# Optimization experiments

Measured on AMD Instinct MI355X. Metric: run time of the kernel, lower is better.

The kernel has to match this reference:

```python
"""Two-layer hybrid streaming-encoder trunk, chunk-causal with CHUNK = 64 frames.

Inputs : x   (BATCH, SEQ, D_MODEL) float32 residual stream
         mem (BATCH, MEM_TOKENS, D_MODEL) float32 memory tokens
         plus per-layer weights (stacked over layers of the same type).
Output : (BATCH, SEQ, D_MODEL).

Even layers: one combined input projection split into two head groups,
  A = chunked band attention (own chunk + 8 previous) with clipped relative-position bias,
  B = multi-head latent attention (low-rank q / kv latents, decoupled rotary key);
  head outputs concatenated -> one output projection.
Odd layers: one combined input projection split into
  C = DSA sparse attention (lightning indexer, top-k gathered keys, rotary),
  D = forgetting attention (cumulative log forget-gate bias);
  head outputs concatenated -> one output projection.
Every layer: mixer -> memory cross-attention (4 heads) -> PEER product-key expert FFN,
each sub-layer followed by DeepNorm post-LayerNorm  x <- LN(alpha * x + f(x)).
"""
import jax, jax.numpy as jnp
from jax import lax
import numpy as np

D_MODEL = 4096
BATCH = 2
SEQ = 4096
DEPTH = 2

CHUNK = 64
Q_BLOCK = 128
HEAD_DIM = 128
N_MIX_HEADS = D_MODEL // HEAD_DIM
A_HEADS = N_MIX_HEADS // 2
LEFT_CHUNKS = 8
BAND = (LEFT_CHUNKS + 1) * CHUNK
REL_CLIP = 256
B_HEADS = N_MIX_HEADS // 2
MLA_Q_LORA = 1536
MLA_KV_LORA = 512
MLA_NOPE = 128
MLA_ROPE = 64
MLA_V = 128
C_HEADS = N_MIX_HEADS // 2
C_KV_HEADS = 4
IDX_HEADS = 32
IDX_HD = 64
DSA_TOPK_MAX = 256
D_HEADS = N_MIX_HEADS // 2
FOX_FORGET_BIAS = 2.0
MEM_TOKENS = 256
MEM_HEADS = 4
MEM_HD = 128
PEER_HEADS = 8
PEER_DKEY = 256
N_KEYS = 128
N_EXPERTS = N_KEYS * N_KEYS
PEER_TOPK = 16
PEER_BLOCK = 64
ROPE_THETA = 10000.0
LN_EPS = 1e-5
RMS_EPS = 1e-6
DEEPNORM_ALPHA = (2 * DEPTH) ** 0.25
DEEPNORM_BETA = (8 * DEPTH) ** -0.25
N_EVEN = (DEPTH + 1) // 2
N_ODD = DEPTH // 2

A_W = A_HEADS * HEAD_DIM
AB_SPLITS = [A_W, A_W, A_W, MLA_Q_LORA, MLA_KV_LORA, MLA_ROPE]
AB_IN_COLS = sum(AB_SPLITS)
AB_MIX = A_HEADS * HEAD_DIM + B_HEADS * MLA_V
C_QW = C_HEADS * HEAD_DIM
C_KW = C_KV_HEADS * HEAD_DIM
D_W = D_HEADS * HEAD_DIM
CD_SPLITS = [C_QW, C_KW, C_KW, IDX_HEADS * IDX_HD, IDX_HD, IDX_HEADS, D_W, D_W, D_W, D_HEADS]
CD_IN_COLS = sum(CD_SPLITS)
CD_MIX = C_QW + D_W
MEM_W = MEM_HEADS * MEM_HD


def split_cols(h, sizes):
    offs = [int(o) for o in np.cumsum(sizes)[:-1]]
    return jnp.split(h, offs, axis=-1)


def layer_norm(x, g, b):
    xf = x.astype(jnp.float32)
    xc = xf - jnp.mean(xf, -1, keepdims=True)
    var = jnp.mean(xc * xc, -1, keepdims=True)
    return (xc * lax.rsqrt(var + LN_EPS) * g + b).astype(x.dtype)


def rms_norm(x, g):
    xf = x.astype(jnp.float32)
    return (xf * lax.rsqrt(jnp.mean(xf * xf, -1, keepdims=True) + RMS_EPS) * g).astype(x.dtype)


def rope(x):
    S, dim = x.shape[1], x.shape[-1]
    half = dim // 2
    inv = ROPE_THETA ** (-jnp.arange(half, dtype=jnp.float32) * 2.0 / dim)
    ang = jnp.arange(S, dtype=jnp.float32)[:, None] * inv[None, :]
    cos = jnp.cos(ang)[None, :, None, :]
    sin = jnp.sin(ang)[None, :, None, :]
    xf = x.astype(jnp.float32)
    x1, x2 = xf[..., :half], xf[..., half:]
    return jnp.concatenate([x1 * cos - x2 * sin, x2 * cos + x1 * sin], -1).astype(x.dtype)


def swept_attention(q, k, v, frame_causal, log_decay_cum=None):
    B, S, H, dk = q.shape
    scale = dk ** -0.5
    kpos = jnp.arange(S)
    ct = None if log_decay_cum is None else jnp.swapaxes(log_decay_cum, 1, 2)

    def block(i):
        start = i * Q_BLOCK
        qb = lax.dynamic_slice_in_dim(q, start, Q_BLOCK, axis=1)
        qpos = start + jnp.arange(Q_BLOCK)
        s = jnp.einsum('bqhd,bkhd->bhqk', qb, k, preferred_element_type=jnp.float32) * scale
        if frame_causal:
            mask = kpos[None, :] <= qpos[:, None]
        else:
            mask = (kpos[None, :] // CHUNK) <= (qpos[:, None] // CHUNK)
        if ct is not None:
            cq = lax.dynamic_slice_in_dim(ct, start, Q_BLOCK, axis=2)
            s = s + cq[..., :, None] - ct[:, :, None, :]
        p = jax.nn.softmax(jnp.where(mask, s, -jnp.inf), axis=-1)
        return jnp.einsum('bhqk,bkhd->bqhd', p.astype(v.dtype), v)

    out = lax.map(block, jnp.arange(S // Q_BLOCK))
    return jnp.swapaxes(out, 0, 1).reshape(B, S, H, v.shape[-1])


def chunk_band_attention(q, k, v, rel_bias):
    B, S, H, d = q.shape
    pad = LEFT_CHUNKS * CHUNK
    kp = jnp.pad(k, ((0, 0), (pad, 0), (0, 0), (0, 0)))
    vp = jnp.pad(v, ((0, 0), (pad, 0), (0, 0), (0, 0)))
    rel = jnp.arange(CHUNK)[:, None] + pad - jnp.arange(BAND)[None, :]
    bias = rel_bias[:, jnp.clip(rel, -REL_CLIP, REL_CLIP) + REL_CLIP].astype(jnp.float32)
    scale = d ** -0.5

    def block(c):
        qb = lax.dynamic_slice_in_dim(q, c * CHUNK, CHUNK, axis=1)
        kb = lax.dynamic_slice_in_dim(kp, c * CHUNK, BAND, axis=1)
        vb = lax.dynamic_slice_in_dim(vp, c * CHUNK, BAND, axis=1)
        s = jnp.einsum('bqhd,bkhd->bhqk', qb, kb, preferred_element_type=jnp.float32) * scale + bias
        valid = (c * CHUNK - pad + jnp.arange(BAND)) >= 0
        p = jax.nn.softmax(jnp.where(valid, s, -jnp.inf), axis=-1)
        return jnp.einsum('bhqk,bkhd->bqhd', p.astype(vb.dtype), vb)

    out = lax.map(block, jnp.arange(S // CHUNK))
    return jnp.swapaxes(out, 0, 1).reshape(B, S, H, d)


def dsa_attention(q, k, v, qi, ki, wi):
    B, S, H, d = q.shape
    G = k.shape[2]
    R = H // G
    topk = min(DSA_TOPK_MAX, S // 4)
    scale = d ** -0.5
    kchunk = jnp.arange(S) // CHUNK
    wi = wi.astype(jnp.float32) * IDX_HEADS ** -0.5
    gather = jax.vmap(lambda t, ii: t[ii])

    def block(i):
        start = i * Q_BLOCK
        qb = lax.dynamic_slice_in_dim(q, start, Q_BLOCK, axis=1)
        qib = lax.dynamic_slice_in_dim(qi, start, Q_BLOCK, axis=1)
        wib = lax.dynamic_slice_in_dim(wi, start, Q_BLOCK, axis=1)
        qchunk = (start + jnp.arange(Q_BLOCK)) // CHUNK
        idx_logit = jnp.einsum('bqhd,bkd->bqhk', qib, ki, preferred_element_type=jnp.float32) * IDX_HD ** -0.5
        score = jnp.einsum('bqh,bqhk->bqk', wib, jax.nn.relu(idx_logit))
        admissible = kchunk[None, :] <= qchunk[:, None]
        _, sel = lax.top_k(jnp.where(admissible, score, -jnp.inf), topk)
        sel_ok = kchunk[sel] <= qchunk[None, :, None]
        k_sel = gather(k, sel)
        v_sel = gather(v, sel)
        s = jnp.einsum('bqgrd,bqkgd->bqgrk', qb.reshape(B, Q_BLOCK, G, R, d), k_sel,
                       preferred_element_type=jnp.float32) * scale
        p = jax.nn.softmax(jnp.where(sel_ok[:, :, None, None, :], s, -jnp.inf), axis=-1)
        o = jnp.einsum('bqgrk,bqkgd->bqgrd', p.astype(v.dtype), v_sel)
        return o.reshape(B, Q_BLOCK, H, d)

    out = lax.map(block, jnp.arange(S // Q_BLOCK))
    return jnp.swapaxes(out, 0, 1).reshape(B, S, H, d)


def mixer_ab(x, w_in, rel_bias, q_norm, w_uq, kv_norm, w_ukv, w_out):
    B, S, _ = x.shape
    qa, ka, va, cq, ckv, kr = split_cols(x @ w_in, AB_SPLITS)
    oa = chunk_band_attention(qa.reshape(B, S, A_HEADS, HEAD_DIM), ka.reshape(B, S, A_HEADS, HEAD_DIM),
                              va.reshape(B, S, A_HEADS, HEAD_DIM), rel_bias)
    qb = (rms_norm(cq, q_norm) @ w_uq).reshape(B, S, B_HEADS, MLA_NOPE + MLA_ROPE)
    qb = jnp.concatenate([qb[..., :MLA_NOPE], rope(qb[..., MLA_NOPE:])], -1)
    kv = (rms_norm(ckv, kv_norm) @ w_ukv).reshape(B, S, B_HEADS, MLA_NOPE + MLA_V)
    k_rope = jnp.broadcast_to(rope(kr[:, :, None, :]), (B, S, B_HEADS, MLA_ROPE))
    kb = jnp.concatenate([kv[..., :MLA_NOPE], k_rope], -1)
    ob = swept_attention(qb, kb, kv[..., MLA_NOPE:], frame_causal=False)
    o = jnp.concatenate([oa.reshape(B, S, -1), ob.reshape(B, S, -1)], -1)
    return o @ w_out


def mixer_cd(x, w_in, forget_bias, w_out):
    B, S, _ = x.shape
    qc, kc, vc, qi, ki, wi, qd, kd, vd, fd = split_cols(x @ w_in, CD_SPLITS)
    oc = dsa_attention(rope(qc.reshape(B, S, C_HEADS, HEAD_DIM)),
                       rope(kc.reshape(B, S, C_KV_HEADS, HEAD_DIM)),
                       vc.reshape(B, S, C_KV_HEADS, HEAD_DIM),
                       rope(qi.reshape(B, S, IDX_HEADS, IDX_HD)),
                       rope(ki[:, :, None, :])[:, :, 0, :],
                       wi)
    log_f = jax.nn.log_sigmoid(fd.astype(jnp.float32) + forget_bias.astype(jnp.float32))
    cum = lax.cumsum(log_f, axis=1)
    od = swept_attention(qd.reshape(B, S, D_HEADS, HEAD_DIM), kd.reshape(B, S, D_HEADS, HEAD_DIM),
                         vd.reshape(B, S, D_HEADS, HEAD_DIM), frame_causal=True, log_decay_cum=cum)
    o = jnp.concatenate([oc.reshape(B, S, -1), od.reshape(B, S, -1)], -1)
    return o @ w_out


def memory_cross_attention(x, mem, w_q, w_kv, w_o):
    B, S, _ = x.shape
    M = mem.shape[1]
    q = (x @ w_q).reshape(B, S, MEM_HEADS, MEM_HD)
    kv = (mem @ w_kv).reshape(B, M, 2, MEM_HEADS, MEM_HD)
    s = jnp.einsum('bshd,bmhd->bhsm', q, kv[:, :, 0], preferred_element_type=jnp.float32) * MEM_HD ** -0.5
    p = jax.nn.softmax(s, axis=-1)
    o = jnp.einsum('bhsm,bmhd->bshd', p.astype(kv.dtype), kv[:, :, 1])
    return o.reshape(B, S, MEM_W) @ w_o


def peer_ffn(x, w_q, sub_keys, u_tab, v_tab):
    B, S, D = x.shape
    q = (x @ w_q).reshape(B, S, PEER_HEADS, 2, PEER_DKEY // 2)
    s = jnp.einsum('bshpd,hpnd->bshpn', q, sub_keys, preferred_element_type=jnp.float32)
    top_s, top_i = lax.top_k(s, PEER_TOPK)
    cand_s = (top_s[..., 0, :, None] + top_s[..., 1, None, :]).reshape(B, S, PEER_HEADS, PEER_TOPK * PEER_TOPK)
    cand_i = (top_i[..., 0, :, None] * N_KEYS + top_i[..., 1, None, :]).reshape(B, S, PEER_HEADS, PEER_TOPK * PEER_TOPK)
    best_s, best_j = lax.top_k(cand_s, PEER_TOPK)
    idx = jnp.take_along_axis(cand_i, best_j, axis=-1)
    gate = jax.nn.softmax(best_s, axis=-1)
    nb = (B * S) // PEER_BLOCK
    hk = PEER_HEADS * PEER_TOPK
    xs = (x.reshape(nb, PEER_BLOCK, D), idx.reshape(nb, PEER_BLOCK, hk), gate.reshape(nb, PEER_BLOCK, hk))

    def block(args):
        xb, ib, gb = args
        act = jax.nn.gelu(jnp.einsum('tkd,td->tk', u_tab[ib], xb, preferred_element_type=jnp.float32),
                          approximate=False)
        return jnp.einsum('tk,tkd->td', (gb * act).astype(v_tab.dtype), v_tab[ib])

    return lax.map(block, xs).reshape(B, S, D)


def setup_inputs(seed: int = 0) -> dict:
    key = jax.random.key(seed)
    ks = iter(jax.random.split(key, 24))

    def nrm(shape, scale):
        return jax.random.normal(next(ks), shape, jnp.float32) * scale

    L = DEPTH
    return {
        'x': nrm((BATCH, SEQ, D_MODEL), 1.0),
        'mem': nrm((BATCH, MEM_TOKENS, D_MODEL), 1.0),
        'ab_w_in': nrm((N_EVEN, D_MODEL, AB_IN_COLS), D_MODEL ** -0.5),
        'a_rel_bias': nrm((N_EVEN, A_HEADS, 2 * REL_CLIP + 1), 0.5),
        'b_q_norm': 1.0 + nrm((N_EVEN, MLA_Q_LORA), 0.02),
        'b_w_uq': nrm((N_EVEN, MLA_Q_LORA, B_HEADS * (MLA_NOPE + MLA_ROPE)), MLA_Q_LORA ** -0.5),
        'b_kv_norm': 1.0 + nrm((N_EVEN, MLA_KV_LORA), 0.02),
        'b_w_ukv': nrm((N_EVEN, MLA_KV_LORA, B_HEADS * (MLA_NOPE + MLA_V)), MLA_KV_LORA ** -0.5),
        'ab_w_out': nrm((N_EVEN, AB_MIX, D_MODEL), AB_MIX ** -0.5 * DEEPNORM_BETA),
        'cd_w_in': nrm((N_ODD, D_MODEL, CD_IN_COLS), D_MODEL ** -0.5),
        'd_forget_bias': FOX_FORGET_BIAS + nrm((N_ODD, D_HEADS), 0.1),
        'cd_w_out': nrm((N_ODD, CD_MIX, D_MODEL), CD_MIX ** -0.5 * DEEPNORM_BETA),
        'mem_w_q': nrm((L, D_MODEL, MEM_W), D_MODEL ** -0.5),
        'mem_w_kv': nrm((L, D_MODEL, 2 * MEM_W), D_MODEL ** -0.5),
        'mem_w_o': nrm((L, MEM_W, D_MODEL), MEM_W ** -0.5 * DEEPNORM_BETA),
        'peer_w_q': nrm((L, D_MODEL, PEER_HEADS * PEER_DKEY), D_MODEL ** -0.5),
        'peer_sub_keys': nrm((L, PEER_HEADS, 2, N_KEYS, PEER_DKEY // 2), (PEER_DKEY // 2) ** -0.5),
        'peer_u': nrm((L, N_EXPERTS, D_MODEL), D_MODEL ** -0.5),
        'peer_v': nrm((L, N_EXPERTS, D_MODEL), DEEPNORM_BETA * PEER_HEADS ** -0.5),
        'ln_g': 1.0 + nrm((L, 3, D_MODEL), 0.02),
        'ln_b': nrm((L, 3, D_MODEL), 0.02),
    }


def reference(x, mem, ab_w_in, a_rel_bias, b_q_norm, b_w_uq, b_kv_norm, b_w_ukv, ab_w_out,
              cd_w_in, d_forget_bias, cd_w_out, mem_w_q, mem_w_kv, mem_w_o,
              peer_w_q, peer_sub_keys, peer_u, peer_v, ln_g, ln_b):
    h = x
    for layer in range(DEPTH):
        j = layer // 2
        if layer % 2 == 0:
            y = mixer_ab(h, ab_w_in[j], a_rel_bias[j], b_q_norm[j], b_w_uq[j], b_kv_norm[j], b_w_ukv[j], ab_w_out[j])
        else:
            y = mixer_cd(h, cd_w_in[j], d_forget_bias[j], cd_w_out[j])
        h = layer_norm(DEEPNORM_ALPHA * h + y, ln_g[layer, 0], ln_b[layer, 0])
        y = memory_cross_attention(h, mem, mem_w_q[layer], mem_w_kv[layer], mem_w_o[layer])
        h = layer_norm(DEEPNORM_ALPHA * h + y, ln_g[layer, 1], ln_b[layer, 1])
        y = peer_ffn(h, peer_w_q[layer], peer_sub_keys[layer], peer_u[layer], peer_v[layer])
        h = layer_norm(DEEPNORM_ALPHA * h + y, ln_g[layer, 2], ln_b[layer, 2])
    return h
```

## Files before the change

kernel.hip:

```cpp
#include <hip/hip_runtime.h>
#include <cstdio>
#include <cstdint>

#define GAS __attribute__((address_space(1)))
#define LAS __attribute__((address_space(3)))
typedef unsigned short bf16_t;
typedef short bf16x8 __attribute__((ext_vector_type(8)));
typedef float f32x4 __attribute__((ext_vector_type(4)));
typedef float f32x16 __attribute__((ext_vector_type(16)));
typedef unsigned u32x4 __attribute__((ext_vector_type(4)));
typedef unsigned u32x2 __attribute__((ext_vector_type(2)));
typedef float f32x2 __attribute__((ext_vector_type(2)));

#ifndef PROBE_DUP
#define PROBE_DUP -1
#endif
#ifndef MK_PER_PHASE
#define MK_PER_PHASE 0
#endif

constexpr int NB = 2, SEQ = 4096, T = NB * SEQ, DM = 4096;
constexpr int AB_COLS = 8256, AB_MAIN = 8192, AB_PAD = 8448;
constexpr int CD_COLS = 11376, CD_MAIN = 11264, CD_PAD = 11520;
constexpr float ALPHA = 1.4142135623730951f;
constexpr float LN_EPS = 1e-5f, RMS_EPS = 1e-6f;
constexpr int NPHASE = 29;

constexpr size_t MiB = 1ull << 20;
constexpr size_t WS_CTL = 0, CTL_BYTES = 1 * MiB;
constexpr size_t WS_ROPE128 = 1 * MiB;
constexpr size_t WS_ROPE64 = 3 * MiB;
constexpr size_t WS_RSQ = 4 * MiB;
constexpr size_t WS_RSKV = 4 * MiB + 65536;
constexpr size_t WS_CUM = 5 * MiB;
constexpr size_t WS_LOGF = 5 * MiB + 524288;
constexpr size_t WS_KR = 6 * MiB;
constexpr size_t WS_KI = 7 * MiB;
constexpr size_t WS_WI = 8 * MiB;
constexpr size_t WS_KVM = 9 * MiB;
constexpr size_t WS_MEMB = 11 * MiB;
constexpr size_t WS_MASK = 15 * MiB;
constexpr size_t WS_PIDX = 19 * MiB;
constexpr size_t WS_PGATE = 23 * MiB;
constexpr size_t WS_MEMQ = 27 * MiB;
constexpr size_t WS_MEMO = 35 * MiB;
constexpr size_t WS_SMALL = 43 * MiB;
constexpr size_t WS_W_AB_IN = 64 * MiB;
constexpr size_t WS_W_UQ = 130 * MiB;
constexpr size_t WS_W_UKV = 139 * MiB;
constexpr size_t WS_W_AB_OUT = 143 * MiB;
constexpr size_t WS_W_CD_IN = 175 * MiB;
constexpr size_t WS_W_CD_OUT = 265 * MiB;
constexpr size_t WS_W_MEM_Q = 297 * MiB;
constexpr size_t WS_W_MEM_KV = 305 * MiB;
constexpr size_t WS_W_MEM_O = 321 * MiB;
constexpr size_t WS_W_PEER = 329 * MiB;
constexpr size_t WS_U8 = 361 * MiB;
constexpr size_t WS_V8 = 489 * MiB;
constexpr size_t WS_USC = 48 * MiB;
constexpr size_t WS_VSC = 48 * MiB + 262144;
constexpr size_t WS_XB = 873 * MiB;
constexpr size_t WS_HF = 937 * MiB;
constexpr size_t WS_RES = 1065 * MiB;
constexpr size_t WS_PROJ = 1193 * MiB;
constexpr size_t WS_PSCORE = WS_PROJ;
constexpr size_t WS_ATT = 1369 * MiB;
constexpr size_t WS_QB = 1433 * MiB;
constexpr size_t WS_KVB = 1481 * MiB;
constexpr size_t WS_SCORE = 1433 * MiB;
constexpr size_t WS_MQP = 1561 * MiB;
constexpr size_t WS_END = 1625 * MiB;

constexpr int LDS_BYTES = 147456;
constexpr int LDS_MISC = 140 * 1024;

#define LDS_WAIT() asm volatile("s_waitcnt lgkmcnt(0)" ::: "memory")
__device__ __forceinline__ float bf2f(bf16_t b) { return __uint_as_float(((unsigned)b) << 16); }
__device__ __forceinline__ unsigned f2bf(float f) { unsigned u = __float_as_uint(f); return (u + 0x7fffu + ((u >> 16) & 1u)) >> 16; }
__device__ __forceinline__ unsigned pk2(float lo, float hi) { return f2bf(lo) | (f2bf(hi) << 16); }
__device__ __forceinline__ float wave_sum(float v) {
#pragma unroll
    for (int o = 1; o < 64; o <<= 1) v += __shfl_xor(v, o);
    return v;
}
__device__ __forceinline__ float wave_max(float v) {
#pragma unroll
    for (int o = 1; o < 64; o <<= 1) v = fmaxf(v, __shfl_xor(v, o));
    return v;
}
__device__ __forceinline__ int wave_sum_i(int v) {
#pragma unroll
    for (int o = 1; o < 64; o <<= 1) v += __shfl_xor(v, o);
    return v;
}

#define XB_TMO      128
#define XB_XCNT(j)  (256  + 64 * (j))
#define XB_XSUB(j)  (1280 + 64 * (j))
#define XB_XGEN(j)  (2304 + 64 * (j))
#define XB_TOP      3328
#define XB_TOPGEN   3392
#define XCD_BAR_WORDS 3456
#define XB_SPIN_CAP (1u << 22)

__device__ __forceinline__ unsigned xb_ld(unsigned* p)              { return __hip_atomic_load(p, __ATOMIC_RELAXED, __HIP_MEMORY_SCOPE_AGENT); }
__device__ __forceinline__ unsigned xb_add(unsigned* p, unsigned v) { return __hip_atomic_fetch_add(p, v, __ATOMIC_RELAXED, __HIP_MEMORY_SCOPE_AGENT); }
__device__ __forceinline__ unsigned xb_xcc_id() { return (unsigned)__builtin_amdgcn_s_getreg((3 << 11) | 20) & 0xFu; }
#define XB_SPIN(cond, bar) do { unsigned _sp = 0; while (cond) { __builtin_amdgcn_s_sleep(1); \
    if ((++_sp & 255u) == 0u) { if (xb_ld(&(bar)[XB_TMO])) break; if (_sp > XB_SPIN_CAP) { atomicAdd(&(bar)[XB_TMO], 1u); break; } } } } while (0)

struct XcdBarrier { unsigned* bar; unsigned x; volatile LAS unsigned* st; };

__device__ __forceinline__ XcdBarrier xcd_barrier_post(unsigned* bar, volatile LAS unsigned* st) {
    XcdBarrier b; b.bar = bar; b.x = xb_xcc_id(); b.st = st;
    if (threadIdx.x == 0) (void)xb_add(&bar[XB_XCNT(b.x)], 1u);
    return b;
}
__device__ __forceinline__ void xcd_barrier_complete(unsigned* bar, unsigned x, unsigned& nloc, unsigned& nx) {
    const unsigned G = gridDim.x * gridDim.y * gridDim.z;
    unsigned sum, cnt, mine, sp = 0u;
    for (;;) {
        sum = 0u; cnt = 0u; mine = 0u;
#pragma unroll
        for (unsigned j = 0; j < 16; ++j) { const unsigned c = xb_ld(&bar[XB_XCNT(j)]); sum += c; cnt += (c > 0u) ? 1u : 0u; mine = (j == x) ? c : mine; }
        if (sum == G) break;
        __builtin_amdgcn_s_sleep(1);
        if ((++sp & 255u) == 0u) { if (xb_ld(&bar[XB_TMO])) break; if (sp > XB_SPIN_CAP) { atomicAdd(&bar[XB_TMO], 1u); break; } }
    }
    nloc = mine > 0u ? mine : 1u; nx = cnt > 0u ? cnt : 1u;
}
__device__ __forceinline__ void xcd_barrier(const XcdBarrier& b) {
    asm volatile("s_waitcnt vmcnt(0)" ::: "memory");
    __syncthreads();
    if (threadIdx.x == 0) {
        unsigned* bar = b.bar;
        __builtin_amdgcn_s_waitcnt(0);
        unsigned nloc = b.st[0], nx = b.st[1];
        if (nloc == 0u) { xcd_barrier_complete(bar, b.x, nloc, nx); b.st[0] = nloc; b.st[1] = nx; }
        const unsigned old = xb_add(&bar[XB_XSUB(b.x)], 1u);
        const unsigned gen = old / nloc;
        if (old + 1u == (gen + 1u) * nloc) {
            __builtin_amdgcn_fence(__ATOMIC_RELEASE, "agent");
            asm volatile("s_waitcnt vmcnt(0)" ::: "memory");
            const unsigned og = xb_add(&bar[XB_TOP], 1u);
            const unsigned tg = og / nx;
            if (og + 1u == (tg + 1u) * nx) xb_add(&bar[XB_TOPGEN], 1u);
            else XB_SPIN(xb_ld(&bar[XB_TOPGEN]) == tg, bar);
            __builtin_amdgcn_fence(__ATOMIC_ACQUIRE, "agent");
            xb_add(&bar[XB_XGEN(b.x)], 1u);
            asm volatile("s_waitcnt vmcnt(0)" ::: "memory");
        } else {
            XB_SPIN(xb_ld(&bar[XB_XGEN(b.x)]) == gen, bar);
            __builtin_amdgcn_fence(__ATOMIC_ACQUIRE, "agent");
            asm volatile("s_waitcnt vmcnt(0)" ::: "memory");
        }
    }
    __syncthreads();
}

namespace pg8 {
constexpr int BM = 256, BK = 64, HALF = 128, HTB = HALF * BK * 2, STAGE_BYTES = 8 * HTB, NXCD = 8, WGM = 8;
__host__ __device__ __forceinline__ int lds_byte(int r, int c) { const int st = (r >> 4) * 2 + (c >> 5), rr = r & 15, cc = c & 31, ob = rr * 64 + cc * 2; return st * 1024 + (ob ^ (((ob >> 9) & 1) << 5)); }
__host__ __device__ __forceinline__ void stage_rc(int b, int& R, int& C) { const int st = b / 1024, sb = b % 1024, swz = sb ^ (((sb >> 9) & 1) << 5); R = (st >> 1) * 16 + swz / 64; C = (st & 1) * 32 + (swz % 64) / 2; }
__host__ __device__ __forceinline__ int perm32(int rho) { const int n = rho >> 4, i = rho & 15; return 8 * (i >> 2) + 4 * n + (i & 3); }
struct Unit { int pm, pn, z; };
struct Gemm { const bf16_t* A; const bf16_t* Bt; int M, N, K, lda, ldb; long zA, zB; int nz; };
struct StaticOrder {
    int nM, nN, nZ, nwg, G, c;
    __device__ void init(int M, int N, int Z, int G_, int c_) { nM = M / BM; nN = N / BM; nZ = Z; nwg = nM * nN * nZ; G = G_; c = c_; }
    __device__ bool next(int i, Unit& u) const {
        const long L = (long)i * G + c; if (L >= nwg) return false;
        int wgid = (int)L; { const int q = nwg / NXCD, r = nwg % NXCD, xcd = wgid % NXCD, off = wgid / NXCD; wgid = (xcd < r ? xcd * (q + 1) : r * (q + 1) + (xcd - r) * q) + off; }
        const int per = nM * nN; u.z = wgid / per; wgid -= u.z * per;
        const int nig = WGM * nN, gid = wgid / nig, fm = gid * WGM, gsz = (nM - fm) < WGM ? (nM - fm) : WGM;
        u.pm = fm + ((wgid % nig) % gsz); u.pn = (wgid % nig) / gsz; return true;
    }
};
__device__ __forceinline__ unsigned cvt_pk_bf16(float lo, float hi) { unsigned r; asm volatile("v_cvt_pk_bf16_f32 %0, %1, %2" : "=v"(r) : "v"(lo), "v"(hi)); return r; }
struct EpiF32 {
    static constexpr bool PERM = false;
    float* C; int ldc; long zC;
    __device__ __forceinline__ void operator()(const f32x4 (&acc)[2][2][4][2], const Unit& u, int wr, int wc, int fr, int fq) const {
        const int row0 = u.pm * BM + wr * 64 + fr, col0 = u.pn * BM + wc * 32 + 4 * fq; float* Cz = C + (size_t)u.z * zC;
#pragma unroll
        for (int ai = 0; ai < 2; ++ai)
#pragma unroll
            for (int m = 0; m < 4; ++m) { float* rowp = Cz + (size_t)(row0 + ai * HALF + m * 16) * ldc + col0;
#pragma unroll
                for (int bj = 0; bj < 2; ++bj)
#pragma unroll
                    for (int n = 0; n < 2; ++n) *(f32x4*)(rowp + bj * HALF + n * 16) = acc[ai][bj][m][n]; }
    }
};
struct EpiResid {
    static constexpr bool PERM = false;
    const float* base; float* out; int ldc;
    __device__ __forceinline__ void operator()(const f32x4 (&acc)[2][2][4][2], const Unit& u, int wr, int wc, int fr, int fq) const {
        const int row0 = u.pm * BM + wr * 64 + fr, col0 = u.pn * BM + wc * 32 + 4 * fq;
#pragma unroll
        for (int ai = 0; ai < 2; ++ai)
#pragma unroll
            for (int m = 0; m < 4; ++m) { const size_t off = (size_t)(row0 + ai * HALF + m * 16) * ldc + col0;
#pragma unroll
                for (int bj = 0; bj < 2; ++bj)
#pragma unroll
                    for (int n = 0; n < 2; ++n) { const f32x4 bs = *(const f32x4*)(base + off + bj * HALF + n * 16); *(f32x4*)(out + off + bj * HALF + n * 16) = bs * ALPHA + acc[ai][bj][m][n]; }
                asm volatile("" ::: "memory"); }
    }
};
struct EpiBf16 {
    static constexpr bool PERM = true;
    bf16_t* O; int ldc; const float* rs;
    __device__ __forceinline__ void operator()(const f32x4 (&acc)[2][2][4][2], const Unit& u, int wr, int wc, int fr, int fq) const {
        const int row0 = u.pm * BM + wr * 64 + fr, col0 = u.pn * BM + wc * 32 + 8 * fq;
#pragma unroll
        for (int ai = 0; ai < 2; ++ai)
#pragma unroll
            for (int m = 0; m < 4; ++m) { const int row = row0 + ai * HALF + m * 16; bf16_t* rowp = O + (size_t)row * ldc + col0; const float sc = rs ? rs[row] : 1.f;
#pragma unroll
                for (int bj = 0; bj < 2; ++bj) { const f32x4 v0 = acc[ai][bj][m][0] * sc, v1 = acc[ai][bj][m][1] * sc;
                    u32x4 wv; wv.x = cvt_pk_bf16(v0[0], v0[1]); wv.y = cvt_pk_bf16(v0[2], v0[3]); wv.z = cvt_pk_bf16(v1[0], v1[1]); wv.w = cvt_pk_bf16(v1[2], v1[3]);
                    *(u32x4*)(rowp + bj * HALF) = wv; } }
    }
};
template <class Epi, class Sched>
__device__ __forceinline__ void gemm_phase(LAS unsigned char* lds, const Gemm g, const Sched& S, const Epi& E) {
    const int tid = threadIdx.x, wid = __builtin_amdgcn_readfirstlane(tid >> 6), lane = tid & 63, wr = wid >> 2, wc = wid & 3, fr = lane & 15, fq = lane >> 4;
    const int K = g.K, nt = K / BK;
    unsigned voffA[2], voffB[2];
#pragma unroll
    for (int i = 0; i < 2; ++i) { int R, C; stage_rc(tid * 16 + i * 8192, R, C); const int Rb = Epi::PERM ? ((R & ~31) + perm32(R & 31)) : R;
        voffA[i] = (unsigned)(R * g.lda + C) * 2u; voffB[i] = (unsigned)(Rb * g.ldb + C) * 2u; }
    const size_t kstep = (size_t)(BK * 2);
    const size_t hA = (size_t)HALF * g.lda * 2, hB = (size_t)HALF * g.ldb * 2;
    const size_t tA = 2 * hA, tB = 2 * hB;
    const unsigned ldsw = (unsigned)wid * 1024u;
    const int aoff = lds_byte(wr * 64 + fr, fq * 8), boff = lds_byte(wc * 32 + fr, fq * 8);
#define PG8_SA(b, h) (((b) * 2 + (h)) * HTB)
#define PG8_SB(b, h) ((4 + (b) * 2 + (h)) * HTB)
#define PG8_STAGE(bufoff, gbase, voff) do { _Pragma("unroll") for (int _i = 0; _i < 2; ++_i) \
        __builtin_amdgcn_global_load_lds((const unsigned*)((const char*)(gbase) + (voff)[_i]), (LAS unsigned*)(lds + (bufoff) + ldsw + _i * 8192), 16, 0, 0); } while (0)
#define PG8_LDA(dst, b, h) do { _Pragma("unroll") for (int m = 0; m < 4; ++m) _Pragma("unroll") for (int k = 0; k < 2; ++k) dst[m][k] = *(const LAS bf16x8*)(lds + PG8_SA(b, h) + aoff + m * 2048 + k * 1024); } while (0)
#define PG8_LDB(dst, b, h) do { _Pragma("unroll") for (int n = 0; n < 2; ++n) _Pragma("unroll") for (int k = 0; k < 2; ++k) dst[n][k] = *(const LAS bf16x8*)(lds + PG8_SB(b, h) + boff + n * 2048 + k * 1024); } while (0)
#define PG8_MMA(ai, bj, At, Bt) do { __builtin_amdgcn_s_setprio(1); _Pragma("unroll") for (int m = 0; m < 4; ++m) _Pragma("unroll") for (int n = 0; n < 2; ++n) _Pragma("unroll") for (int k = 0; k < 2; ++k) \
        acc[ai][bj][m][n] = __builtin_amdgcn_mfma_f32_16x16x32_bf16(Bt[n][k], At[m][k], acc[ai][bj][m][n], 0, 0, 0); __builtin_amdgcn_s_setprio(0); } while (0)
#define PG8_WAIT_V(n) asm volatile("s_waitcnt vmcnt(" #n ")" ::: "memory")
#define PG8_WAIT_L(n) asm volatile("s_waitcnt lgkmcnt(" #n ")" ::: "memory")
#define PG8_BAR __builtin_amdgcn_s_barrier()
#define PG8_SCHED __builtin_amdgcn_sched_barrier(0)
    Unit cur, nxt; int ui = 0;
    if (!S.next(0, cur)) return;
    f32x4 acc[2][2][4][2];
#pragma unroll
    for (int a = 0; a < 2; ++a)
#pragma unroll
        for (int b = 0; b < 2; ++b)
#pragma unroll
            for (int m = 0; m < 4; ++m)
#pragma unroll
                for (int n = 0; n < 2; ++n) acc[a][b][m][n] = (f32x4){0.f, 0.f, 0.f, 0.f};
    bf16x8 At[4][2], B0[2][2], B1[2][2];
    const char* cA = (const char*)g.A + (size_t)cur.pm * tA + (size_t)cur.z * g.zA * 2; const char* cB = (const char*)g.Bt + (size_t)cur.pn * tB + (size_t)cur.z * g.zB * 2;
    PG8_STAGE(PG8_SB(0, 0), cB, voffB); PG8_STAGE(PG8_SA(0, 0), cA, voffA); PG8_STAGE(PG8_SB(0, 1), cB + hB, voffB); PG8_STAGE(PG8_SA(0, 1), cA + hA, voffA);
    if (wr == 1) PG8_BAR;
    PG8_WAIT_V(4); PG8_BAR;
    PG8_STAGE(PG8_SB(1, 0), cB + kstep, voffB); PG8_STAGE(PG8_SA(1, 0), cA + kstep, voffA); PG8_STAGE(PG8_SB(1, 1), cB + hB + kstep, voffB);
    PG8_WAIT_V(6); PG8_BAR;
    for (;;) {
        const bool has_next = S.next(ui + 1, nxt);
        const char* nA = has_next ? (const char*)g.A + (size_t)nxt.pm * tA + (size_t)nxt.z * g.zA * 2 : cA; const char* nB = has_next ? (const char*)g.Bt + (size_t)nxt.pn * tB + (size_t)nxt.z * g.zB * 2 : cB;
        for (int t = 0; t < nt; t += 2) {
            const bool last = (t == nt - 2);
            const char* a1 = cA + (size_t)(t + 1) * kstep;
            const char* a2 = last ? nA : cA + (size_t)(t + 2) * kstep; const char* b2 = last ? nB : cB + (size_t)(t + 2) * kstep;
            const char* a3 = a2 + kstep; const char* b3 = b2 + kstep;
            PG8_LDB(B0, 0, 0); PG8_SCHED; PG8_LDA(At, 0, 0); PG8_STAGE(PG8_SA(1, 1), a1 + hA, voffA);
            PG8_WAIT_L(8); PG8_BAR; PG8_WAIT_L(0); PG8_MMA(0, 0, At, B0); PG8_BAR; PG8_SCHED;
            PG8_LDB(B1, 0, 1); PG8_STAGE(PG8_SB(0, 0), b2, voffB);
            PG8_BAR; PG8_WAIT_L(0); PG8_MMA(0, 1, At, B1); PG8_BAR;
            PG8_LDA(At, 0, 1); PG8_STAGE(PG8_SA(0, 0), a2, voffA);
            PG8_BAR; PG8_WAIT_L(0); PG8_MMA(1, 0, At, B0); PG8_BAR; PG8_SCHED;
            PG8_STAGE(PG8_SB(0, 1), b2 + hB, voffB);
            PG8_WAIT_V(6); PG8_BAR; PG8_MMA(1, 1, At, B1); PG8_BAR;
            PG8_LDB(B0, 1, 0); PG8_SCHED; PG8_LDA(At, 1, 0); PG8_STAGE(PG8_SA(0, 1), a2 + hA, voffA);
            PG8_WAIT_L(8); PG8_BAR; PG8_WAIT_L(0); PG8_MMA(0, 0, At, B0); PG8_BAR; PG8_SCHED;
            PG8_LDB(B1, 1, 1); PG8_STAGE(PG8_SB(1, 0), b3, voffB);
            PG8_BAR; PG8_WAIT_L(0); PG8_MMA(0, 1, At, B1); PG8_BAR;
            PG8_LDA(At, 1, 1); PG8_STAGE(PG8_SA(1, 0), a3, voffA);
            PG8_BAR; PG8_WAIT_L(0); PG8_MMA(1, 0, At, B0); PG8_BAR; PG8_SCHED;
            PG8_STAGE(PG8_SB(1, 1), b3 + hB, voffB);
            PG8_WAIT_V(6); PG8_BAR; PG8_MMA(1, 1, At, B1); PG8_BAR;
        }
        E(acc, cur, wr, wc, fr, fq);
        if (!has_next) break;
#pragma unroll
        for (int a = 0; a < 2; ++a)
#pragma unroll
            for (int b = 0; b < 2; ++b)
#pragma unroll
                for (int m = 0; m < 4; ++m)
#pragma unroll
                    for (int n = 0; n < 2; ++n) acc[a][b][m][n] = (f32x4){0.f, 0.f, 0.f, 0.f};
        cur = nxt; cA = nA; cB = nB; ++ui;
    }
    PG8_WAIT_V(0);
    if (wr == 0) PG8_BAR;
    PG8_BAR;
#undef PG8_SA
#undef PG8_SB
#undef PG8_STAGE
#undef PG8_LDA
#undef PG8_LDB
#undef PG8_MMA
#undef PG8_WAIT_V
#undef PG8_WAIT_L
#undef PG8_BAR
#undef PG8_SCHED
}
}

struct Args { const float* in[21]; float* out; unsigned char* ws; int ph_lo, ph_hi; };
enum { I_X = 0, I_MEM, I_AB_W_IN, I_A_REL_BIAS, I_B_Q_NORM, I_B_W_UQ, I_B_KV_NORM, I_B_W_UKV, I_AB_W_OUT, I_CD_W_IN, I_D_FORGET_BIAS, I_CD_W_OUT,
       I_MEM_W_Q, I_MEM_W_KV, I_MEM_W_O, I_PEER_W_Q, I_PEER_SUB_KEYS, I_PEER_U, I_PEER_V, I_LN_G, I_LN_B };

struct WI { int tid, lane, wave, gw, ngw, bid, nblk; };

__device__ __forceinline__ void tr_item(const float* W, int K, int ld, int c0, int nc, bf16_t* WT, int r0, const float* scale, LAS float* scr, int item, int lane) {
    const int nblk = (nc + 63) >> 6, kb = item / nblk, nb = item - kb * nblk, k0 = 64 * kb, n0 = 64 * nb;
    const int ln = (lane & 15) * 4, lk = lane >> 4; const bool ok = n0 + ln < nc;
    const float* src = W + (size_t)(k0 + lk) * ld + c0 + n0 + ln;
    f32x4 v[16];
#pragma unroll
    for (int i = 0; i < 16; ++i) v[i] = ok ? *(const f32x4*)(src + (size_t)(4 * i) * ld) : (f32x4){0.f, 0.f, 0.f, 0.f};
#pragma unroll
    for (int i = 0; i < 16; ++i) { const int kk = lk + 4 * i; const float s = scale ? scale[k0 + kk] : 1.f; LAS float* d = scr + kk * 65 + ln;
        d[0] = v[i].x * s; d[1] = v[i].y * s; d[2] = v[i].z * s; d[3] = v[i].w * s; }
    LDS_WAIT();
    const int c = lane & 7;
#pragma unroll
    for (int j = 0; j < 8; ++j) { const int n = (lane >> 3) + 8 * j; const LAS float* s = scr + (8 * c) * 65 + n;
        u32x4 o; o.x = pk2(s[0 * 65], s[1 * 65]); o.y = pk2(s[2 * 65], s[3 * 65]); o.z = pk2(s[4 * 65], s[5 * 65]); o.w = pk2(s[6 * 65], s[7 * 65]);
        if (n0 + n < nc) *(u32x4*)(WT + (size_t)(r0 + n0 + n) * K + k0 + 8 * c) = o; }
    LDS_WAIT();
}
__device__ __forceinline__ void cvt_rows(const float* src, bf16_t* dst, size_t n, size_t i0, size_t stride) {
    size_t i = i0 * 8;
    for (; i + 3 * stride * 8 < n; i += 4 * stride * 8) {
        f32x4 a[4], b[4];
#pragma unroll
        for (int q = 0; q < 4; ++q) { a[q] = *(const f32x4*)(src + i + q * stride * 8); b[q] = *(const f32x4*)(src + i + q * stride * 8 + 4); }
#pragma unroll
        for (int q = 0; q < 4; ++q) { u32x4 o; o.x = pk2(a[q].x, a[q].y); o.y = pk2(a[q].z, a[q].w); o.z = pk2(b[q].x, b[q].y); o.w = pk2(b[q].z, b[q].w); *(u32x4*)(dst + i + q * stride * 8) = o; }
    }
    for (; i < n; i += stride * 8) {
        const f32x4 a = *(const f32x4*)(src + i), b = *(const f32x4*)(src + i + 4);
        u32x4 o; o.x = pk2(a.x, a.y); o.y = pk2(a.z, a.w); o.z = pk2(b.x, b.y); o.w = pk2(b.z, b.w);
        *(u32x4*)(dst + i) = o;
    }
}
__device__ __forceinline__ void ph_convert(const Args& a, LAS unsigned char* lds, const WI& w) {
    unsigned char* ws = a.ws;
    LAS float* scr = (LAS float*)(lds + w.wave * 16640);
    constexpr int J1 = 64 * 129, J2 = 24 * 48, J3 = 8 * 64, J4 = 64 * 64, J5 = 64 * 80, J6 = 64 * 96, J7 = 64 * 2, J8 = 64 * 1, J9 = 64 * 64,
                  J10 = 64 * 8, J12 = 64 * 16, J14 = 8 * 64;
    constexpr int NJ = J1 + J2 + J3 + J4 + J5 + J6 + J7 + J8 + J9 + 2 * J10 + 2 * J12 + 2 * J14;
    for (int it = w.gw; it < NJ; it += w.ngw) {
        int r = it; const float* src; int K, ld, c0 = 0, nc, r0 = 0; bf16_t* dst; const float* sc = nullptr;
        if (r < J1) { src = a.in[I_AB_W_IN]; K = 4096; ld = AB_COLS; nc = AB_COLS; dst = (bf16_t*)(ws + WS_W_AB_IN); }
        else if ((r -= J1) < J2) { src = a.in[I_B_W_UQ]; K = 1536; ld = 3072; nc = 3072; dst = (bf16_t*)(ws + WS_W_UQ); sc = a.in[I_B_Q_NORM]; }
        else if ((r -= J2) < J3) { src = a.in[I_B_W_UKV]; K = 512; ld = 4096; nc = 4096; dst = (bf16_t*)(ws + WS_W_UKV); sc = a.in[I_B_KV_NORM]; }
        else if ((r -= J3) < J4) { src = a.in[I_AB_W_OUT]; K = 4096; ld = 4096; nc = 4096; dst = (bf16_t*)(ws + WS_W_AB_OUT); }
        else if ((r -= J4) < J5) { src = a.in[I_CD_W_IN]; K = 4096; ld = CD_COLS; c0 = 0; nc = 5120; r0 = 0; dst = (bf16_t*)(ws + WS_W_CD_IN); }
        else if ((r -= J5) < J6) { src = a.in[I_CD_W_IN]; K = 4096; ld = CD_COLS; c0 = 5216; nc = 6144; r0 = 5120; dst = (bf16_t*)(ws + WS_W_CD_IN); }
        else if ((r -= J6) < J7) { src = a.in[I_CD_W_IN]; K = 4096; ld = CD_COLS; c0 = 5120; nc = 96; r0 = 11264; dst = (bf16_t*)(ws + WS_W_CD_IN); }
        else if ((r -= J7) < J8) { src = a.in[I_CD_W_IN]; K = 4096; ld = CD_COLS; c0 = 11360; nc = 16; r0 = 11360; dst = (bf16_t*)(ws + WS_W_CD_IN); }
        else if ((r -= J8) < J9) { src = a.in[I_CD_W_OUT]; K = 4096; ld = 4096; nc = 4096; dst = (bf16_t*)(ws + WS_W_CD_OUT); }
        else if ((r -= J9) < 2 * J10) { const int l = r / J10; r -= l * J10; src = a.in[I_MEM_W_Q] + (size_t)l * 4096 * 512; K = 4096; ld = 512; nc = 512; dst = (bf16_t*)(ws + WS_W_MEM_Q) + (size_t)l * 512 * 4096; }
        else if ((r -= 2 * J10) < 2 * J12) { const int l = r / J12; r -= l * J12; src = a.in[I_MEM_W_KV] + (size_t)l * 4096 * 1024; K = 4096; ld = 1024; nc = 1024; dst = (bf16_t*)(ws + WS_W_MEM_KV) + (size_t)l * 1024 * 4096; }
        else { r -= 2 * J12; const int l = r / J14; r -= l * J14; src = a.in[I_MEM_W_O] + (size_t)l * 512 * 4096; K = 512; ld = 4096; nc = 4096; dst = (bf16_t*)(ws + WS_W_MEM_O) + (size_t)l * 4096 * 512; }
        tr_item(src, K, ld, c0, nc, dst, r0, sc, scr, r, w.lane);
    }
    { const size_t gt = (size_t)w.gw * 64 + w.lane, ng = (size_t)w.ngw * 64;
      bf16_t* p1 = (bf16_t*)(ws + WS_W_AB_IN) + (size_t)AB_COLS * 4096; const size_t n1 = (size_t)(AB_PAD - AB_COLS) * 4096;
      for (size_t i = gt * 8; i < n1; i += ng * 8) *(u32x4*)(p1 + i) = (u32x4){0u, 0u, 0u, 0u};
      bf16_t* p2 = (bf16_t*)(ws + WS_W_CD_IN) + (size_t)CD_COLS * 4096; const size_t n2 = (size_t)(CD_PAD - CD_COLS) * 4096;
      for (size_t i = gt * 8; i < n2; i += ng * 8) *(u32x4*)(p2 + i) = (u32x4){0u, 0u, 0u, 0u};
      cvt_rows(a.in[I_X], (bf16_t*)(ws + WS_XB), (size_t)T * DM, gt, ng);
      cvt_rows(a.in[I_MEM], (bf16_t*)(ws + WS_MEMB), (size_t)512 * DM, gt, ng);
      for (int r = w.gw; r < 65536; r += w.ngw) { const int tbl = r >> 15, rr = r & 32767;
          const float* srow = (tbl ? a.in[I_PEER_V] : a.in[I_PEER_U]) + (size_t)rr * DM + 32 * w.lane;
          unsigned char* dbase = ws + (tbl ? WS_V8 : WS_U8);
          f32x4 v[2][8];
#pragma unroll
          for (int i = 0; i < 2; ++i)
#pragma unroll
              for (int q = 0; q < 8; ++q) v[i][q] = *(const f32x4*)(srow + 2048 * i + 4 * q);
          unsigned scb = 0u;
#pragma unroll
          for (int i = 0; i < 2; ++i) { float bm = 0.f;
#pragma unroll
              for (int q = 0; q < 8; ++q) bm = fmaxf(bm, fmaxf(fmaxf(fabsf(v[i][q].x), fabsf(v[i][q].y)), fmaxf(fabsf(v[i][q].z), fabsf(v[i][q].w))));
              int b = 128; if (bm > 0.f) { b = (int)ceilf(8.f * __log2f(bm * (1.f / 6.f)) + 0.02f) + 128; b = b < 0 ? 0 : (b > 255 ? 255 : b); }
              const float inv = __builtin_amdgcn_exp2f((float)(128 - b) * 0.125f);
              u32x4 o;
#pragma unroll
              for (int d = 0; d < 4; ++d) { unsigned wv = 0u; const f32x4 p0 = v[i][2 * d] * inv, p1 = v[i][2 * d + 1] * inv;
                  wv = __builtin_amdgcn_cvt_scalef32_pk_fp4_f32(wv, p0.x, p0.y, 1.0f, 0); wv = __builtin_amdgcn_cvt_scalef32_pk_fp4_f32(wv, p0.z, p0.w, 1.0f, 1);
                  wv = __builtin_amdgcn_cvt_scalef32_pk_fp4_f32(wv, p1.x, p1.y, 1.0f, 2); wv = __builtin_amdgcn_cvt_scalef32_pk_fp4_f32(wv, p1.z, p1.w, 1.0f, 3); o[d] = wv; }
              *(u32x4*)(dbase + (size_t)rr * 2048 + 1024 * i + 16 * w.lane) = o;
              scb |= (unsigned)b << (8 * i); }
          ((unsigned short*)(dbase + 64 * MiB))[(size_t)rr * 64 + w.lane] = (unsigned short)scb; }
      float* r128 = (float*)(ws + WS_ROPE128); float* r64 = (float*)(ws + WS_ROPE64);
      for (size_t i = gt; i < (size_t)SEQ * 96; i += ng) {
          const int s = (int)(i / 96), j = (int)(i % 96); const bool big = j < 64; const int ii = big ? j : j - 64;
          const double rr = big ? 0.8659643233600653 : 0.7498942093324559; double inv = 1.0;
          for (int q = 0; q < ii; ++q) inv *= rr;
          const double rev = (double)s * inv * 0.15915494309189535; const float fr = (float)(rev - rint(rev));
          const float cs = __builtin_amdgcn_cosf(fr), sn = __builtin_amdgcn_sinf(fr);
          float* o = big ? (r128 + ((size_t)s * 64 + ii) * 2) : (r64 + ((size_t)s * 32 + ii) * 2);
          o[0] = cs; o[1] = sn; }
    }
    {
        LAS float* Ks = (LAS float*)lds; LAS float* Ws = Ks + 128 * 129;
        const int tk = w.tid & 31, tn = w.tid >> 5;
        for (int it = w.bid; it < 2 * 16 * 32; it += w.nblk) {
            const int l = it >> 9, hp = (it >> 5) & 15, kb = it & 31;
            __syncthreads();
            const float* keys = a.in[I_PEER_SUB_KEYS] + ((size_t)(l * 16 + hp) * 128) * 128;
            const float* wq = a.in[I_PEER_W_Q] + ((size_t)l * 4096 + (size_t)kb * 128) * 2048 + hp * 128;
            for (int e = w.tid; e < 128 * 128; e += 512) { const int rrow = e >> 7, d = e & 127; Ks[rrow * 129 + d] = keys[(size_t)rrow * 128 + d]; Ws[rrow * 129 + d] = wq[(size_t)rrow * 2048 + d]; }
            __syncthreads();
            float acc[8][4];
#pragma unroll
            for (int x = 0; x < 8; ++x)
#pragma unroll
                for (int y = 0; y < 4; ++y) acc[x][y] = 0.f;
            for (int d = 0; d < 128; ++d) {
                float kv[8], wv[4];
#pragma unroll
                for (int x = 0; x < 8; ++x) kv[x] = Ks[(tn + 16 * x) * 129 + d];
#pragma unroll
                for (int y = 0; y < 4; ++y) wv[y] = Ws[(tk + 32 * y) * 129 + d];
#pragma unroll
                for (int x = 0; x < 8; ++x)
#pragma unroll
                    for (int y = 0; y < 4; ++y) acc[x][y] += kv[x] * wv[y];
            }
            bf16_t* dst = (bf16_t*)(ws + WS_W_PEER) + ((size_t)l * 2048 + hp * 128) * 4096 + kb * 128;
#pragma unroll
            for (int x = 0; x < 8; ++x)
#pragma unroll
                for (int y = 0; y < 4; ++y) dst[(size_t)(tn + 16 * x) * 4096 + tk + 32 * y] = (bf16_t)f2bf(acc[x][y]);
        }
        __syncthreads();
    }
}

__device__ __forceinline__ int crow(int r, int hi) { return (r & 3) + 8 * (r >> 2) + 4 * hi; }
template <class F>
__device__ __forceinline__ void naive_gemm(const bf16_t* A, int lda, const bf16_t* Bt, int ldb, int M, int N, int K, const WI& w, F epi) {
    const int tm = M >> 5, tn = (N + 31) >> 5;
    const int i = w.lane & 31, g = w.lane >> 5;
    for (int tile = w.gw; tile < tm * tn; tile += w.ngw) {
        const int bn = tile / tm, bm = tile - bn * tm;
        const bf16_t* ap = A + (size_t)(bm * 32 + i) * lda + 8 * g;
        const int nrow = bn * 32 + i; const bool nv = nrow < N;
        const bf16_t* bp = Bt + (size_t)(nv ? nrow : 0) * ldb + 8 * g;
        f32x16 acc = {};
#pragma unroll 4
        for (int k = 0; k < K; k += 16) {
            const bf16x8 av = *(const bf16x8*)(ap + k);
            bf16x8 bv = *(const bf16x8*)(bp + k);
            if (!nv) bv = (bf16x8){0, 0, 0, 0, 0, 0, 0, 0};
            acc = __builtin_amdgcn_mfma_f32_32x32x16_bf16(av, bv, acc, 0, 0, 0);
        }
#pragma unroll
        for (int r = 0; r < 16; ++r) { const int row = bm * 32 + crow(r, g), col = bn * 32 + i; if (col < N) epi(row, col, acc[r]); }
    }
}

__device__ __forceinline__ void ln_rows(const float* src, const float* g, const float* b, float* dstf, bf16_t* dstb, const WI& w) {
    for (int m = w.gw; m < T; m += w.ngw) {
        const f32x4* xr = (const f32x4*)(src + (size_t)m * DM) + w.lane;
        f32x4 v[16]; float s = 0.f;
#pragma unroll
        for (int j = 0; j < 16; ++j) { v[j] = xr[64 * j]; s += (v[j].x + v[j].y) + (v[j].z + v[j].w); }
        const float mean = wave_sum(s) * (1.f / DM); float s2 = 0.f;
#pragma unroll
        for (int j = 0; j < 16; ++j) { v[j] = v[j] - mean; s2 += (v[j].x * v[j].x + v[j].y * v[j].y) + (v[j].z * v[j].z + v[j].w * v[j].w); }
        const float rstd = 1.f / sqrtf(wave_sum(s2) * (1.f / DM) + LN_EPS);
#pragma unroll
        for (int j = 0; j < 16; ++j) {
            const int c = 4 * w.lane + 256 * j;
            const f32x4 gg = *(const f32x4*)(g + c), bb = *(const f32x4*)(b + c);
            const f32x4 o = v[j] * rstd * gg + bb;
            *(f32x4*)(dstf + (size_t)m * DM + c) = o;
            if (dstb) { u32x2 p; p.x = pk2(o.x, o.y); p.y = pk2(o.z, o.w); *(u32x2*)(dstb + (size_t)m * DM + c) = p; }
        }
    }
}

template <int MODE>
__device__ __forceinline__ void attn_naive(const Args& a, int layer, LAS float* qs, const WI& w) {
    constexpr int H = (MODE == 4) ? 4 : 16, DK = (MODE == 1) ? 192 : 128;
    const float scale = (MODE == 1) ? 0.07216878364870322f : 0.08838834764831845f;
    unsigned char* ws = a.ws;
    const float NEG = -__builtin_inff();
    for (int it = w.gw; it < T * H; it += w.ngw) {
        const int h = it / T, t = it - h * T, b = t / SEQ, sp = t - b * SEQ, c = sp >> 6;
        const bf16_t* qp; const bf16_t* kbase; const bf16_t* vbase; int ldk, ldv; bf16_t* op;
        int s_lo = 0, s_hi;
        if (MODE == 0) { const bf16_t* P = (const bf16_t*)(ws + WS_PROJ); qp = P + (size_t)t * AB_MAIN + h * 128; kbase = P + (size_t)b * SEQ * AB_MAIN + 2048 + h * 128; vbase = kbase + 2048; ldk = ldv = AB_MAIN;
            op = (bf16_t*)(ws + WS_ATT) + (size_t)t * DM + h * 128; s_lo = (c - 8) * 64; if (s_lo < 0) s_lo = 0; s_hi = (c + 1) * 64; }
        else if (MODE == 1) { qp = (const bf16_t*)(ws + WS_QB) + (size_t)t * 3072 + h * 192; kbase = (const bf16_t*)(ws + WS_KVB) + (size_t)b * SEQ * 4096 + h * 256; vbase = kbase + 128; ldk = ldv = 4096;
            op = (bf16_t*)(ws + WS_ATT) + (size_t)t * DM + 2048 + h * 128; s_hi = (c + 1) * 64; }
        else if (MODE == 2) { const bf16_t* P = (const bf16_t*)(ws + WS_PROJ); qp = P + (size_t)t * CD_MAIN + h * 128; kbase = P + (size_t)b * SEQ * CD_MAIN + 2048 + (h >> 2) * 128; vbase = kbase + 512; ldk = ldv = CD_MAIN;
            op = (bf16_t*)(ws + WS_ATT) + (size_t)t * DM + h * 128; s_hi = (c + 1) * 64; }
        else if (MODE == 3) { const bf16_t* P = (const bf16_t*)(ws + WS_PROJ); qp = P + (size_t)t * CD_MAIN + 5120 + h * 128; kbase = P + (size_t)b * SEQ * CD_MAIN + 7168 + h * 128; vbase = kbase + 2048; ldk = ldv = CD_MAIN;
            op = (bf16_t*)(ws + WS_ATT) + (size_t)t * DM + 2048 + h * 128; s_hi = sp + 1; }
        else { qp = (const bf16_t*)(ws + WS_MEMQ) + (size_t)t * 512 + h * 128; kbase = (const bf16_t*)(ws + WS_KVM) + ((size_t)layer * 512 + b * 256) * 1024 + h * 128; vbase = kbase + 512; ldk = ldv = 1024;
            op = (bf16_t*)(ws + WS_MEMO) + (size_t)t * 512 + h * 128; s_hi = 256; }
        LDS_WAIT();
        if (MODE == 4) { const float* mq = (const float*)(ws + WS_MQP) + (size_t)t * 512 + h * 128;
            for (int d = w.lane; d < DK; d += 64) qs[d] = bf2f((bf16_t)f2bf((mq[d] + mq[d + (size_t)T * 512]) + (mq[d + (size_t)2 * T * 512] + mq[d + (size_t)3 * T * 512]))); }
        else for (int d = w.lane; d < DK; d += 64) qs[d] = bf2f(qp[d]);
        LDS_WAIT();
        const float* cum = (const float*)(ws + WS_CUM) + ((size_t)b * 16 + h) * SEQ;
        const float ct = (MODE == 3) ? cum[sp] : 0.f;
        const float* relb = a.in[I_A_REL_BIAS] + h * 513;
        const unsigned* mrow = (const unsigned*)(ws + WS_MASK) + (size_t)t * 128;
        float m = NEG, l = 0.f, o0 = 0.f, o1 = 0.f;
        for (int s0 = s_lo; s0 < s_hi; s0 += 64) {
            const int s = s0 + w.lane; bool valid = s < s_hi;
            if (MODE == 2) { if (valid) valid = (mrow[s >> 5] >> (s & 31)) & 1u; }
            float x = NEG;
            if (valid) {
                const bf16_t* kp = kbase + (size_t)s * ldk; float acc = 0.f;
#pragma unroll 4
                for (int d0 = 0; d0 < 128; d0 += 8) { const bf16x8 kv = *(const bf16x8*)(kp + d0);
#pragma unroll
                    for (int e = 0; e < 8; ++e) acc += qs[d0 + e] * bf2f((bf16_t)kv[e]); }
                if (MODE == 1) { const bf16_t* kr = (const bf16_t*)(ws + WS_KR) + ((size_t)b * SEQ + s) * 64;
#pragma unroll 4
                    for (int d0 = 0; d0 < 64; d0 += 8) { const bf16x8 kv = *(const bf16x8*)(kr + d0);
#pragma unroll
                        for (int e = 0; e < 8; ++e) acc += qs[128 + d0 + e] * bf2f((bf16_t)kv[e]); } }
                x = acc * scale;
                if (MODE == 0) { int rel = sp - s; rel = rel < -256 ? -256 : (rel > 256 ? 256 : rel); x += relb[rel + 256]; }
                if (MODE == 3) x += ct - cum[s];
            }
            const float mx = wave_max(x);
            if (mx == NEG) continue;
            const float mn = fmaxf(m, mx); const float p = valid ? __expf(x - mn) : 0.f; const float al = __expf(m - mn);
            l = l * al + wave_sum(p); o0 *= al; o1 *= al; m = mn;
            for (int j = 0; j < 64; ++j) { const float pj = __shfl(p, j);
                if (pj != 0.f) { const bf16_t* vp = vbase + (size_t)(s0 + j) * ldv; o0 += pj * bf2f(vp[w.lane]); o1 += pj * bf2f(vp[w.lane + 64]); } }
        }
        const float rl = 1.f / l;
        op[w.lane] = (bf16_t)f2bf(o0 * rl); op[w.lane + 64] = (bf16_t)f2bf(o1 * rl);
    }
}

namespace fa {
constexpr int SHM_V = 64 * 128 * 2;
constexpr int LDS_V = 0, LDS_K = 2 * SHM_V, LDS_WS = LDS_K + 2 * 64 * 384, LDS_RELB = LDS_WS + 8 * 64 * 4, LDS_CS = LDS_RELB + 2304, LDS_END = LDS_CS + 512;
#define FA_KSWZ(row, colB, RS) ((row) * (RS) + ((colB) ^ (((row) & 7) << 4)))
__device__ __forceinline__ int v_st(int k, int c) { const int kk = (k & ~0xC) | ((k & 4) << 1) | ((k & 8) >> 1); return ((kk >> 3) * 4 + (c >> 5)) * 512 + ((kk & 7) * 32 + (c & 31)) * 2; }
__device__ __forceinline__ int v_rd_base(int lane) { return ((lane & 3) << 3) | (((lane >> 2) & 3) << 6) | (((lane >> 4) & 1) << 5) | (((lane >> 5) & 1) << 8); }
__device__ __forceinline__ unsigned cvtpk(float lo, float hi) { unsigned r; asm volatile("v_cvt_pk_bf16_f32 %0, %1, %2" : "=v"(r) : "v"(lo), "v"(hi)); return r; }
typedef short s16x4 __attribute__((ext_vector_type(4)));

template <int DK>
__device__ __forceinline__ void qkt(f32x16& p0, f32x16& p1, LAS const char* Kb, int r32, int hi, const bf16x8* qr) {
    constexpr int RS = DK * 2;
    p0 = f32x16{}; p1 = f32x16{};
    LAS const char* kb[4];
#pragma unroll
    for (int dd = 0; dd < 4; ++dd) kb[dd] = Kb + FA_KSWZ(r32, (dd * 16 + hi * 8) * 2, RS);
#pragma unroll
    for (int d0 = 0; d0 < DK / 16; ++d0) { LAS const char* ap = kb[d0 & 3] + (d0 >> 2) * 128;
        const bf16x8 b0 = *(LAS const bf16x8*)ap;
        const bf16x8 b1 = *(LAS const bf16x8*)(ap + 32 * RS);
        p0 = __builtin_amdgcn_mfma_f32_32x32x16_bf16(b0, qr[d0], p0, 0, 0, 0);
        p1 = __builtin_amdgcn_mfma_f32_32x32x16_bf16(b1, qr[d0], p1, 0, 0, 0); }
}
__device__ __forceinline__ void pv_tile(f32x16* o, int vb0, bf16x8 pa0, bf16x8 pa1, bf16x8 pa2, bf16x8 pa3) {
#define FA_TRRD(dst, off) asm volatile("ds_read_b64_tr_b16 %0, %1 offset:%2" : "=&v"(dst) : "v"(vb0), "i"(off) : "memory")
#define FA_PV_D0(d0) do { s16x4 l0, l1, l2, l3, h0, h1, h2, h3; constexpr int b_ = (d0) * 512; \
        FA_TRRD(l0, b_); FA_TRRD(h0, b_ + 2048); FA_TRRD(l1, b_ + 4096); FA_TRRD(h1, b_ + 6144); FA_TRRD(l2, b_ + 8192); FA_TRRD(h2, b_ + 10240); FA_TRRD(l3, b_ + 12288); FA_TRRD(h3, b_ + 14336); \
        asm volatile("s_waitcnt lgkmcnt(0)" ::: "memory"); __builtin_amdgcn_sched_barrier(0); \
        o[d0] = __builtin_amdgcn_mfma_f32_32x32x16_bf16(pa0, (bf16x8){l0[0], l0[1], l0[2], l0[3], h0[0], h0[1], h0[2], h0[3]}, o[d0], 0, 0, 0); \
        o[d0] = __builtin_amdgcn_mfma_f32_32x32x16_bf16(pa1, (bf16x8){l1[0], l1[1], l1[2], l1[3], h1[0], h1[1], h1[2], h1[3]}, o[d0], 0, 0, 0); \
        o[d0] = __builtin_amdgcn_mfma_f32_32x32x16_bf16(pa2, (bf16x8){l2[0], l2[1], l2[2], l2[3], h2[0], h2[1], h2[2], h2[3]}, o[d0], 0, 0, 0); \
        o[d0] = __builtin_amdgcn_mfma_f32_32x32x16_bf16(pa3, (bf16x8){l3[0], l3[1], l3[2], l3[3], h3[0], h3[1], h3[2], h3[3]}, o[d0], 0, 0, 0); } while (0)
    FA_PV_D0(0); FA_PV_D0(1); FA_PV_D0(2); FA_PV_D0(3);
#undef FA_PV_D0
#undef FA_TRRD
}
__device__ __forceinline__ void softmax_tile(f32x16& p0, f32x16& p1, float& m_reg, float& l_reg, float& alpha, bf16x8& pa0, bf16x8& pa1, bf16x8& pa2, bf16x8& pa3) {
    float pmax = p0[0];
#pragma unroll
    for (int r = 1; r < 16; ++r) pmax = fmaxf(pmax, p0[r]);
#pragma unroll
    for (int r = 0; r < 16; ++r) pmax = fmaxf(pmax, p1[r]);
    { auto rr = __builtin_amdgcn_permlane32_swap(__float_as_uint(pmax), __float_as_uint(pmax), false, false);
      pmax = fmaxf(__uint_as_float(rr[0]), __uint_as_float(rr[1])); }
    const float mn = fmaxf(m_reg, pmax); alpha = __builtin_amdgcn_exp2f(m_reg - mn); m_reg = mn;
#pragma unroll
    for (int r = 0; r < 16; ++r) { p0[r] = __builtin_amdgcn_exp2f(p0[r] - mn); p1[r] = __builtin_amdgcn_exp2f(p1[r] - mn); }
    float ps = 0.f;
#pragma unroll
    for (int r = 0; r < 16; ++r) ps += p0[r];
#pragma unroll
    for (int r = 0; r < 16; ++r) ps += p1[r];
    { auto rr = __builtin_amdgcn_permlane32_swap(__float_as_uint(ps), __float_as_uint(ps), false, false);
      ps = __uint_as_float(rr[0]) + __uint_as_float(rr[1]); }
    l_reg = l_reg * alpha + ps;
#define FA_PK4(P, B_, OUT) do { unsigned a0 = cvtpk(P[B_+0], P[B_+1]), a1 = cvtpk(P[B_+2], P[B_+3]); \
        unsigned b0 = cvtpk(P[B_+4], P[B_+5]), b1 = cvtpk(P[B_+6], P[B_+7]); \
        auto r0 = __builtin_amdgcn_permlane32_swap(a0, b0, false, false); auto r1 = __builtin_amdgcn_permlane32_swap(a1, b1, false, false); \
        u32x4 wv = {r0[0], r1[0], r0[1], r1[1]}; OUT = *reinterpret_cast<bf16x8*>(&wv); } while (0)
    FA_PK4(p0, 0, pa0); FA_PK4(p0, 8, pa1); FA_PK4(p1, 0, pa2); FA_PK4(p1, 8, pa3);
#undef FA_PK4
}

template <int MODE>
__device__ __forceinline__ void attn_unit(const Args& a, int layer, LAS unsigned char* lds, int b, int h, int qb) {
    constexpr int DK = (MODE == 1) ? 192 : 128, RS = DK * 2, SHM_K = 64 * RS, NQ = DK / 16;
    constexpr float C2 = (MODE == 1) ? 1.4426950408889634f * 0.07216878364870322f : 1.4426950408889634f * 0.08838834764831845f;
    constexpr float L2E = 1.4426950408889634f;
    unsigned char* ws = a.ws;
    const int tid = threadIdx.x, wid = __builtin_amdgcn_readfirstlane(tid >> 6), lane = tid & 63, r32 = lane & 31, hi = lane >> 5;
    const int P0 = qb * 256, qlo = P0 + wid * 32, row = qlo + r32, cw = qlo >> 6;
    const size_t tb = (size_t)b * SEQ;
    const float NEG = -__builtin_inff();
    const bf16_t* Kg; const bf16_t* Vg; int ldk, ldv; bf16_t* Og; int ldo; int j_lo = 0, j_hi;
    if (MODE == 0) { const bf16_t* P = (const bf16_t*)(ws + WS_PROJ); Kg = P + tb * AB_MAIN + 2048 + h * 128; Vg = Kg + 2048; ldk = ldv = AB_MAIN; Og = (bf16_t*)(ws + WS_ATT) + (tb + qlo) * DM + h * 128; ldo = DM;
        j_lo = (P0 >> 6) - 8; if (j_lo < 0) j_lo = 0; j_hi = (P0 >> 6) + 4; }
    else if (MODE == 1) { Kg = (const bf16_t*)(ws + WS_KVB) + tb * 4096 + h * 256; Vg = Kg + 128; ldk = ldv = 4096; Og = (bf16_t*)(ws + WS_ATT) + (tb + qlo) * DM + 2048 + h * 128; ldo = DM; j_hi = (P0 >> 6) + 4; }
    else if (MODE == 2) { const bf16_t* P = (const bf16_t*)(ws + WS_PROJ); Kg = P + tb * CD_MAIN + 2048 + (h >> 2) * 128; Vg = Kg + 512; ldk = ldv = CD_MAIN; Og = (bf16_t*)(ws + WS_ATT) + (tb + qlo) * DM + h * 128; ldo = DM; j_hi = (P0 >> 6) + 4; }
    else if (MODE == 3) { const bf16_t* P = (const bf16_t*)(ws + WS_PROJ); Kg = P + tb * CD_MAIN + 7168 + h * 128; Vg = Kg + 2048; ldk = ldv = CD_MAIN; Og = (bf16_t*)(ws + WS_ATT) + (tb + qlo) * DM + 2048 + h * 128; ldo = DM; j_hi = (P0 >> 6) + 4; }
    else { Kg = (const bf16_t*)(ws + WS_KVM) + ((size_t)layer * 512 + b * 256) * 1024 + h * 128; Vg = Kg + 512; ldk = ldv = 1024; Og = (bf16_t*)(ws + WS_MEMO) + (tb + qlo) * 512 + h * 128; ldo = 512; j_hi = 4; }
    const int NT = j_hi - j_lo;
    bf16x8 qr[NQ];
    if (MODE == 4) { const float* mq = (const float*)(ws + WS_MQP) + (tb + row) * 512 + h * 128;
#pragma unroll
        for (int d0 = 0; d0 < NQ; ++d0) { const float* p = mq + d0 * 16 + hi * 8; f32x4 s0 = {0.f, 0.f, 0.f, 0.f}, s1 = s0;
#pragma unroll
            for (int z = 0; z < 4; ++z) { s0 += *(const f32x4*)(p + (size_t)z * T * 512); s1 += *(const f32x4*)(p + (size_t)z * T * 512 + 4); }
            u32x4 wv = {cvtpk(s0[0], s0[1]), cvtpk(s0[2], s0[3]), cvtpk(s1[0], s1[1]), cvtpk(s1[2], s1[3])}; qr[d0] = *reinterpret_cast<bf16x8*>(&wv); } }
    else { const bf16_t* Qg;
        if (MODE == 0) Qg = (const bf16_t*)(ws + WS_PROJ) + (tb + row) * AB_MAIN + h * 128;
        else if (MODE == 1) Qg = (const bf16_t*)(ws + WS_QB) + (tb + row) * 3072 + h * 192;
        else if (MODE == 2) Qg = (const bf16_t*)(ws + WS_PROJ) + (tb + row) * CD_MAIN + h * 128;
        else Qg = (const bf16_t*)(ws + WS_PROJ) + (tb + row) * CD_MAIN + 5120 + h * 128;
#pragma unroll
        for (int d0 = 0; d0 < NQ; ++d0) qr[d0] = *(const bf16x8*)(Qg + d0 * 16 + hi * 8); }
    LAS char* V_lds = (LAS char*)lds + LDS_V; LAS char* K_lds = (LAS char*)lds + LDS_K;
    LAS float* wsc = (LAS float*)(lds + LDS_WS) + wid * 64; LAS float* relb = (LAS float*)(lds + LDS_RELB); LAS float* csl = (LAS float*)(lds + LDS_CS);
    const int vbase = (int)(unsigned)(uintptr_t)V_lds + v_rd_base(lane);
    const bf16_t* KRg = (const bf16_t*)(ws + WS_KR) + tb * 64;
    const float* cum = (const float*)(ws + WS_CUM) + ((size_t)b * 16 + h) * SEQ;
    const unsigned* mrow = (const unsigned*)(ws + WS_MASK) + (tb + row) * 128;
    float ctl = 0.f; if (MODE == 3) ctl = cum[row] * L2E;
    if (MODE == 0) { const float* rb = a.in[I_A_REL_BIAS] + h * 513; for (int i = tid; i < 513; i += 512) relb[i] = rb[i] * L2E; }
    float m_reg = -1e30f, l_reg = 0.f; f32x16 o[4] = {};
    unsigned mk0 = 0u, mk1 = 0u; float st_cs = 0.f;
    constexpr int NKI = (DK == 192) ? 3 : 2;
    int koff[NKI]; bool krope[NKI]; int voff[2];
#pragma unroll
    for (int i = 0; i < NKI; ++i) { const int off = (wid * NKI + i) * 1024 + lane * 16; const int rw = off / RS, sw = off - rw * RS, cb = sw ^ ((rw & 7) << 4);
        krope[i] = (DK == 192) && (cb >= 256); koff[i] = krope[i] ? rw * 64 + ((cb - 256) >> 1) : rw * ldk + (cb >> 1); }
#pragma unroll
    for (int i = 0; i < 2; ++i) { const int off = (wid * 2 + i) * 1024 + lane * 16; const int sub = off >> 9, within = off & 511, kk = ((sub >> 2) << 3) | (within >> 6);
        const int k = (kk & ~0xC) | ((kk & 4) << 1) | ((kk & 8) >> 1), c = (sub & 3) * 32 + ((within & 63) >> 1); voff[i] = k * ldv + c; }
#define FA_DMA(j, bf) do { const int k0_ = (j) * 64; \
        _Pragma("unroll") for (int i_ = 0; i_ < NKI; ++i_) { const bf16_t* s_ = (DK == 192 && krope[i_]) ? (KRg + (size_t)k0_ * 64 + koff[i_]) : (Kg + (size_t)k0_ * ldk + koff[i_]); \
            __builtin_amdgcn_global_load_lds((const unsigned*)s_, (LAS unsigned*)(K_lds + (bf) * SHM_K + (wid * NKI + i_) * 1024), 16, 0, 0); } \
        _Pragma("unroll") for (int i_ = 0; i_ < 2; ++i_) \
            __builtin_amdgcn_global_load_lds((const unsigned*)(Vg + (size_t)k0_ * ldv + voff[i_]), (LAS unsigned*)(V_lds + (bf) * SHM_V + (wid * 2 + i_) * 1024), 16, 0, 0); \
        if (MODE == 3) { if (tid < 64) st_cs = cum[k0_ + tid] * L2E; } } while (0)
#define FA_CSW(bf) do { if (MODE == 3) { if (tid < 64) csl[(bf) * 64 + tid] = st_cs; } } while (0)
    __syncthreads();
    FA_DMA(j_lo, 0); asm volatile("s_waitcnt vmcnt(0)" ::: "memory"); FA_CSW(0);
    __syncthreads();
#pragma unroll 1
    for (int t = 0; t < NT; ++t) {
        const int buf = t & 1, j = j_lo + t, kbp = j * 64;
        if (t + 1 < NT) FA_DMA(j + 1, buf ^ 1);
        bool act;
        if (MODE == 0) act = (j >= cw - 8) && (j <= cw);
        else if (MODE == 1 || MODE == 2) act = (j <= cw);
        else if (MODE == 3) act = (kbp <= qlo + 31);
        else act = true;
        if (MODE == 2) { if (act) { const u32x2 mm = *(const u32x2*)(mrow + 2 * j); mk0 = mm.x; mk1 = mm.y; } }
        if (act) {
            f32x16 p0, p1;
            qkt<DK>(p0, p1, K_lds + buf * SHM_K, r32, hi, qr);
            if (MODE == 0) {
                if (qlo - (kbp + 63) >= 256) { const float bf_ = relb[512];
#pragma unroll
                    for (int r = 0; r < 16; ++r) { p0[r] = fmaf(p0[r], C2, bf_); p1[r] = fmaf(p1[r], C2, bf_); } }
                else { const int dq = row - kbp - 4 * hi;
#pragma unroll
                    for (int r = 0; r < 16; ++r) { const int c = (r & 3) + 8 * (r >> 2);
                        int i0 = dq - c; i0 = i0 < -256 ? -256 : (i0 > 256 ? 256 : i0); int i1 = dq - c - 32; i1 = i1 < -256 ? -256 : (i1 > 256 ? 256 : i1);
                        p0[r] = fmaf(p0[r], C2, relb[i0 + 256]); p1[r] = fmaf(p1[r], C2, relb[i1 + 256]); } }
            } else if (MODE == 3) {
                LAS const float* cs = csl + buf * 64 + 4 * hi;
#pragma unroll
                for (int q4 = 0; q4 < 4; ++q4) { const f32x4 c0 = *(LAS const f32x4*)(cs + 8 * q4), c1 = *(LAS const f32x4*)(cs + 32 + 8 * q4);
#pragma unroll
                    for (int e = 0; e < 4; ++e) { p0[4 * q4 + e] = fmaf(p0[4 * q4 + e], C2, ctl - c0[e]); p1[4 * q4 + e] = fmaf(p1[4 * q4 + e], C2, ctl - c1[e]); } }
                if (kbp + 63 > qlo) { const int dq = row - kbp - 4 * hi;
#pragma unroll
                    for (int r = 0; r < 16; ++r) { const int c = (r & 3) + 8 * (r >> 2); if (dq - c < 0) p0[r] = NEG; if (dq - c - 32 < 0) p1[r] = NEG; } }
            } else {
#pragma unroll
                for (int r = 0; r < 16; ++r) { p0[r] *= C2; p1[r] *= C2; }
                if (MODE == 2) {
#pragma unroll
                    for (int r = 0; r < 16; ++r) { const int c = (r & 3) + 8 * (r >> 2) + 4 * hi; if (!((mk0 >> c) & 1u)) p0[r] = NEG; if (!((mk1 >> c) & 1u)) p1[r] = NEG; } }
            }
            float alpha; bf16x8 pa0, pa1, pa2, pa3;
            softmax_tile(p0, p1, m_reg, l_reg, alpha, pa0, pa1, pa2, pa3);
            if (__any(alpha < 1.f)) { if (hi == 0) wsc[r32] = alpha; LDS_WAIT();
#pragma unroll
                for (int r = 0; r < 16; ++r) { const float al = wsc[crow(r, hi)];
#pragma unroll
                    for (int d_ = 0; d_ < 4; ++d_) o[d_][r] *= al; }
                LDS_WAIT(); }
            pv_tile(o, vbase + buf * SHM_V, pa0, pa1, pa2, pa3);
        }
        asm volatile("s_waitcnt vmcnt(0)" ::: "memory");
        if (t + 1 < NT) FA_CSW(buf ^ 1);
        __syncthreads();
    }
#undef FA_DMA
#undef FA_CSW
    if (hi == 0) wsc[32 + r32] = l_reg; LDS_WAIT();
#pragma unroll
    for (int r = 0; r < 16; ++r) { const int orow = crow(r, hi); const float rl = __builtin_amdgcn_rcpf(wsc[32 + orow]);
#pragma unroll
        for (int d0 = 0; d0 < 4; ++d0) { const float v = o[d0][r] * rl; const float vn = __shfl_xor(v, 1);
            if ((r32 & 1) == 0) *(unsigned*)(Og + (size_t)orow * ldo + d0 * 32 + r32) = cvtpk(v, vn); } }
    LDS_WAIT();
}
}

__device__ __forceinline__ void rope_pair(float& x1, float& x2, float cs, float sn) { const float a = x1 * cs - x2 * sn, b = x2 * cs + x1 * sn; x1 = a; x2 = b; }
__device__ __forceinline__ void ph_l0_stats(const Args& a, const WI& w) {
    unsigned char* ws = a.ws; const bf16_t* P = (const bf16_t*)(ws + WS_PROJ);
    const float* r64 = (const float*)(ws + WS_ROPE64);
    for (int t = w.gw; t < T; t += w.ngw) {
        const bf16_t* row = P + (size_t)t * AB_MAIN;
        float s = 0.f;
        for (int j = 0; j < 3; ++j) { const bf16x8 v = *(const bf16x8*)(row + 6144 + (j * 64 + w.lane) * 8);
#pragma unroll
            for (int e = 0; e < 8; ++e) { const float f = bf2f((bf16_t)v[e]); s += f * f; } }
        s = wave_sum(s);
        float s2 = 0.f; { const bf16x8 v = *(const bf16x8*)(row + 7680 + w.lane * 8);
#pragma unroll
            for (int e = 0; e < 8; ++e) { const float f = bf2f((bf16_t)v[e]); s2 += f * f; } }
        s2 = wave_sum(s2);
        if (w.lane == 0) { ((float*)(ws + WS_RSQ))[t] = 1.f / sqrtf(s * (1.f / 1536.f) + RMS_EPS); ((float*)(ws + WS_RSKV))[t] = 1.f / sqrtf(s2 * (1.f / 512.f) + RMS_EPS); }
        if (w.lane < 32) { const float* sm = (const float*)(ws + WS_MQP) + (size_t)t * 256; const int sp = t & (SEQ - 1);
            float x1 = 0.f, x2 = 0.f;
#pragma unroll
            for (int z = 0; z < 8; ++z) { x1 += sm[(size_t)z * T * 256 + w.lane]; x2 += sm[(size_t)z * T * 256 + w.lane + 32]; } const float cs = r64[((size_t)sp * 32 + w.lane) * 2], sn = r64[((size_t)sp * 32 + w.lane) * 2 + 1];
            rope_pair(x1, x2, cs, sn);
            bf16_t* kr = (bf16_t*)(ws + WS_KR) + (size_t)t * 64; kr[w.lane] = (bf16_t)f2bf(x1); kr[w.lane + 32] = (bf16_t)f2bf(x2); }
    }
}
__device__ __forceinline__ void ph_l0_qrope(const Args& a, const WI& w) {
    unsigned char* ws = a.ws; bf16_t* Q = (bf16_t*)(ws + WS_QB); const float* r64 = (const float*)(ws + WS_ROPE64);
    for (int t = w.gw; t < T; t += w.ngw) {
        const int sp = t & (SEQ - 1);
        for (int e = w.lane; e < 16 * 32; e += 64) { const int h = e >> 5, i = e & 31; bf16_t* q = Q + (size_t)t * 3072 + h * 192 + 128;
            float x1 = bf2f(q[i]), x2 = bf2f(q[i + 32]); rope_pair(x1, x2, r64[((size_t)sp * 32 + i) * 2], r64[((size_t)sp * 32 + i) * 2 + 1]);
            q[i] = (bf16_t)f2bf(x1); q[i + 32] = (bf16_t)f2bf(x2); }
    }
}
__device__ __forceinline__ void ph_l1_elem(const Args& a, LAS float* sml  , const WI& w) {
    unsigned char* ws = a.ws; bf16_t* P = (bf16_t*)(ws + WS_PROJ);
    const float* r128 = (const float*)(ws + WS_ROPE128); const float* r64 = (const float*)(ws + WS_ROPE64);
    for (int t = w.gw; t < T; t += w.ngw) {
        const int b = t / SEQ, sp = t - b * SEQ; bf16_t* row = P + (size_t)t * CD_MAIN;
        for (int e = w.lane; e < 20 * 64; e += 64) { const int h = e >> 6, i = e & 63; bf16_t* q = row + h * 128;
            float x1 = bf2f(q[i]), x2 = bf2f(q[i + 64]); rope_pair(x1, x2, r128[((size_t)sp * 64 + i) * 2], r128[((size_t)sp * 64 + i) * 2 + 1]);
            q[i] = (bf16_t)f2bf(x1); q[i + 64] = (bf16_t)f2bf(x2); }
        for (int e = w.lane; e < 32 * 32; e += 64) { const int h = e >> 5, i = e & 31; bf16_t* q = row + 3072 + h * 64;
            float x1 = bf2f(q[i]), x2 = bf2f(q[i + 32]); rope_pair(x1, x2, r64[((size_t)sp * 32 + i) * 2], r64[((size_t)sp * 32 + i) * 2 + 1]);
            q[i] = (bf16_t)f2bf(x1); q[i + 32] = (bf16_t)f2bf(x2); }
        const float* smp = (const float*)(ws + WS_MQP) + (size_t)t * 256;
        float smv0 = 0.f, smv1 = 0.f;
#pragma unroll
        for (int z = 0; z < 8; ++z) { smv0 += smp[(size_t)z * T * 256 + w.lane]; smv1 += smp[(size_t)z * T * 256 + 64 + w.lane]; }
        LDS_WAIT(); sml[w.lane] = smv0; sml[64 + w.lane] = smv1; LDS_WAIT();
        LAS const float* sm = sml;
        if (w.lane < 32) { float x1 = sm[w.lane], x2 = sm[w.lane + 32]; rope_pair(x1, x2, r64[((size_t)sp * 32 + w.lane) * 2], r64[((size_t)sp * 32 + w.lane) * 2 + 1]);
            bf16_t* ki = (bf16_t*)(ws + WS_KI) + (size_t)t * 64; ki[w.lane] = (bf16_t)f2bf(x1); ki[w.lane + 32] = (bf16_t)f2bf(x2);
            ((float*)(ws + WS_WI))[(size_t)t * 32 + w.lane] = sm[64 + w.lane] * 0.17677669529663687f; }
        if (w.lane < 16) { const float z = sm[96 + w.lane] + a.in[I_D_FORGET_BIAS][w.lane];
            const float lf = fminf(z, 0.f) - log1pf(__expf(-fabsf(z)));
            ((float*)(ws + WS_LOGF))[((size_t)b * 16 + w.lane) * SEQ + sp] = lf; }
    }
}
__device__ __forceinline__ void ph_l1_scan(const Args& a, LAS float* sh  , const WI& w) {
    unsigned char* ws = a.ws;
    for (int it = w.bid; it < NB * 16; it += w.nblk) {
        const float* src = (const float*)(ws + WS_LOGF) + (size_t)it * SEQ + w.tid * 8; float* dst = (float*)(ws + WS_CUM) + (size_t)it * SEQ + w.tid * 8;
        const f32x4 v0 = *(const f32x4*)src, v1 = *(const f32x4*)(src + 4);
        float c[8]; c[0] = v0.x; c[1] = c[0] + v0.y; c[2] = c[1] + v0.z; c[3] = c[2] + v0.w; c[4] = c[3] + v1.x; c[5] = c[4] + v1.y; c[6] = c[5] + v1.z; c[7] = c[6] + v1.w;
        float inc = c[7];
#pragma unroll
        for (int o = 1; o < 64; o <<= 1) { const float v = __shfl_up(inc, o); if (w.lane >= o) inc += v; }
        __syncthreads();
        if (w.lane == 63) sh[w.wave] = inc;
        __syncthreads();
        float base = inc - c[7];
        for (int q = 0; q < w.wave; ++q) base += sh[q];
        *(f32x4*)dst = (f32x4){c[0] + base, c[1] + base, c[2] + base, c[3] + base}; *(f32x4*)(dst + 4) = (f32x4){c[4] + base, c[5] + base, c[6] + base, c[7] + base};
    }
    __syncthreads();
}
__device__ __forceinline__ void ph_l1_index_naive(const Args& a, LAS float* qs  , const WI& w) {
    unsigned char* ws = a.ws; const bf16_t* P = (const bf16_t*)(ws + WS_PROJ); const bf16_t* KI = (const bf16_t*)(ws + WS_KI);
    const float* WIp = (const float*)(ws + WS_WI); float* SC = (float*)(ws + WS_SCORE);
    for (int t = w.gw; t < T; t += w.ngw) {
        const int b = t / SEQ, sp = t - b * SEQ, nadm = ((sp >> 6) + 1) * 64;
        LDS_WAIT();
        for (int e = w.lane; e < 2048; e += 64) qs[e] = bf2f(P[(size_t)t * CD_MAIN + 3072 + e]);
        if (w.lane < 32) qs[2048 + w.lane] = WIp[(size_t)t * 32 + w.lane];
        LDS_WAIT();
        for (int s0 = 0; s0 < nadm; s0 += 64) {
            const int s = s0 + w.lane; const bf16_t* kp = KI + ((size_t)b * SEQ + s) * 64;
            float k[64];
#pragma unroll
            for (int d0 = 0; d0 < 64; d0 += 8) { const bf16x8 kv = *(const bf16x8*)(kp + d0);
#pragma unroll
                for (int e = 0; e < 8; ++e) k[d0 + e] = bf2f((bf16_t)kv[e]); }
            float sc = 0.f;
            for (int h = 0; h < 32; ++h) { float dot = 0.f;
#pragma unroll
                for (int d = 0; d < 64; ++d) dot += qs[h * 64 + d] * k[d];
                sc += qs[2048 + h] * fmaxf(dot * 0.125f, 0.f); }
            SC[((size_t)b * SEQ + sp) * SEQ + s] = sc;
        }
    }
}
__device__ __forceinline__ void ph_l1_index(const Args& a, LAS unsigned char* lds, const WI& w) {
    unsigned char* ws = a.ws; const bf16_t* P = (const bf16_t*)(ws + WS_PROJ); const bf16_t* KI = (const bf16_t*)(ws + WS_KI);
    const float* WIp = (const float*)(ws + WS_WI); float* SC = (float*)(ws + WS_SCORE);
    LAS char* Qs = (LAS char*)lds; LAS float* Wt = (LAS float*)(lds + 131072);
    const int tid = w.tid, r32 = w.lane & 31, hi = w.lane >> 5;
    for (int u = w.bid; u < 256; u += w.nblk) {
        const int b = u >> 7, x = (u >> 1) & 63, half = u & 1;
        for (int pass = 0; pass < 2; ++pass) {
            const int qt = pass ? 127 - x : x; const int t0 = b * SEQ + qt * 32; const int nadm = ((qt * 32) >> 6) * 64 + 64, ngrp = (nadm + 127) >> 7;
            __syncthreads();
            for (int e = tid; e < 32 * 256; e += 512) { const int t = e >> 8, c = e & 255; const u32x4 v = *(const u32x4*)(P + (size_t)(t0 + t) * CD_MAIN + 3072 + c * 8);
                const int cs = (c & ~15) | ((c & 15) ^ (t & 15)); *(LAS u32x4*)(Qs + t * 4096 + cs * 16) = v; }
            for (int e = tid; e < 1024; e += 512) { const int t = e >> 5, h = e & 31; Wt[h * 32 + t] = WIp[(size_t)(t0 + t) * 32 + h] * 0.125f; }
            __syncthreads();
            for (int g = half + 2 * w.wave; g < ngrp; g += 16) {
                const int s0 = g * 128;
                bf16x8 kf[4][4];
#pragma unroll
                for (int j = 0; j < 4; ++j)
#pragma unroll
                    for (int dk = 0; dk < 4; ++dk) kf[j][dk] = *(const bf16x8*)(KI + ((size_t)b * SEQ + s0 + 32 * j + r32) * 64 + dk * 16 + hi * 8);
                f32x16 acc[4] = {};
#pragma unroll 2
                for (int h = 0; h < 32; ++h) {
                    bf16x8 qf[4];
#pragma unroll
                    for (int dk = 0; dk < 4; ++dk) qf[dk] = *(LAS const bf16x8*)(Qs + r32 * 4096 + ((((h >> 1) << 4) | ((((h & 1) << 3) | (dk << 1) | hi) ^ (r32 & 15))) << 4));
                    f32x4 wv[4];
#pragma unroll
                    for (int q4 = 0; q4 < 4; ++q4) wv[q4] = *(LAS const f32x4*)(Wt + h * 32 + 8 * q4 + 4 * hi);
#pragma unroll
                    for (int j = 0; j < 4; ++j) { f32x16 tmp = {};
#pragma unroll
                        for (int dk = 0; dk < 4; ++dk) tmp = __builtin_amdgcn_mfma_f32_32x32x16_bf16(qf[dk], kf[j][dk], tmp, 0, 0, 0);
#pragma unroll
                        for (int r = 0; r < 16; ++r) acc[j][r] = fmaf(wv[r >> 2][r & 3], fmaxf(tmp[r], 0.f), acc[j][r]); }
                }
#pragma unroll
                for (int j = 0; j < 4; ++j)
#pragma unroll
                    for (int r = 0; r < 16; ++r) SC[(size_t)(t0 + crow(r, hi)) * SEQ + s0 + 32 * j + r32] = acc[j][r];
            }
        }
    }
    __syncthreads();
}
__device__ __forceinline__ void ph_l1_select(const Args& a, const WI& w) {
    unsigned char* ws = a.ws; const float* SC = (const float*)(ws + WS_SCORE); unsigned* MK = (unsigned*)(ws + WS_MASK);
    for (int t = w.gw; t < T; t += w.ngw) {
        const int b = t / SEQ, sp = t - b * SEQ, nblk = (sp >> 6) + 1;
        const float* row = SC + ((size_t)b * SEQ + sp) * SEQ;
        unsigned key[64];
#pragma unroll
        for (int j = 0; j < 64; ++j) { unsigned u = 0u; if (j < nblk) { u = __float_as_uint(row[j * 64 + w.lane]); u ^= (u >> 31) ? 0xFFFFFFFFu : 0x80000000u; } key[j] = u; }
        unsigned thr = 0u;
        if (nblk > 4) {
            for (int bit = 31; bit >= 0; --bit) { const unsigned cand = thr | (1u << bit); int cnt = 0;
#pragma unroll
                for (int j = 0; j < 64; ++j) cnt += (key[j] >= cand) ? 1 : 0;
                cnt = wave_sum_i(cnt); if (cnt >= 256) thr = cand; }
        }
        unsigned lo = 0u, hi = 0u;
#pragma unroll
        for (int j = 0; j < 64; ++j) { const bool sel = (j < nblk) && (key[j] >= thr); const unsigned long long bal = __ballot(sel); if (w.lane == j) { lo = (unsigned)bal; hi = (unsigned)(bal >> 32); } }
        *(u32x2*)(MK + (size_t)t * 128 + 2 * w.lane) = (u32x2){lo, hi};
    }
}

__device__ __forceinline__ unsigned tk_key(float v, unsigned payload, unsigned pmask) { const unsigned u = __float_as_uint(v); const unsigned m = (unsigned)((int)u >> 31) | 0x80000000u; return ((u ^ m) & ~pmask) | payload; }
__device__ __forceinline__ float tk_val(unsigned key, unsigned pmask) { const unsigned k = key & ~pmask; const unsigned m = ~(unsigned)((int)k >> 31) | 0x80000000u; return __uint_as_float(k ^ m); }
#define TK_INSERT(TOP, key_) do { unsigned k__ = (key_); \
        _Pragma("unroll") for (int q_ = 0; q_ < 16; ++q_) { const unsigned hi__ = TOP[q_] > k__ ? TOP[q_] : k__; k__ = TOP[q_] > k__ ? k__ : TOP[q_]; TOP[q_] = hi__; } } while (0)
__device__ __forceinline__ unsigned tk_sel16(const unsigned (&arr)[16], unsigned i) {
    unsigned x8[8], x4[4], x2[2];
    const unsigned m0 = 0u - (i & 1u), m1 = 0u - ((i >> 1) & 1u), m2 = 0u - ((i >> 2) & 1u), m3 = 0u - ((i >> 3) & 1u);
#pragma unroll
    for (int q = 0; q < 8; ++q) x8[q] = (arr[2 * q + 1] & m0) | (arr[2 * q] & ~m0);
#pragma unroll
    for (int q = 0; q < 4; ++q) x4[q] = (x8[2 * q + 1] & m1) | (x8[2 * q] & ~m1);
#pragma unroll
    for (int q = 0; q < 2; ++q) x2[q] = (x4[2 * q + 1] & m2) | (x4[2 * q] & ~m2);
    return (x2[1] & m3) | (x2[0] & ~m3); }
__device__ __forceinline__ void ph_peer_topk(const Args& a, const WI& w) {
    unsigned char* ws = a.ws; const float* PST = (const float*)(ws + WS_PSCORE); int* PIDX = (int*)(ws + WS_PIDX); float* PG = (float*)(ws + WS_PGATE);
    for (int task = w.gw; task < 128 * 8; task += w.ngw) {
        const int h = task & 7, t = (task >> 3) * 64 + w.lane;
        unsigned t0[16], t1[16];
#pragma unroll
        for (int k = 0; k < 16; ++k) { t0[k] = 0u; t1[k] = 0u; }
        { const float* col = PST + (size_t)(h * 256) * T + t;
#pragma unroll 8
          for (int i = 0; i < 128; ++i) { const float v = col[(size_t)i * T]; TK_INSERT(t0, tk_key(v, 127u - (unsigned)i, 127u)); } }
        { const float* col = PST + (size_t)(h * 256 + 128) * T + t;
#pragma unroll 8
          for (int i = 0; i < 128; ++i) { const float v = col[(size_t)i * T]; TK_INSERT(t1, tk_key(v, 127u - (unsigned)i, 127u)); } }
        float a0[16], a1[16];
#pragma unroll
        for (int k = 0; k < 16; ++k) { a0[k] = tk_val(t0[k], 127u); a1[k] = tk_val(t1[k], 127u); }
        unsigned bk[16];
#pragma unroll
        for (int k = 0; k < 16; ++k) bk[k] = 0u;
#pragma unroll
        for (int i = 0; i < 16; ++i)
#pragma unroll
            for (int j = 0; j < 16; ++j) if ((i + 1) * (j + 1) <= 16) TK_INSERT(bk, tk_key(a0[i] + a1[j], 255u - (unsigned)(i * 16 + j), 255u));
        const float top = tk_val(bk[0], 255u); float den = 0.f; float ex[16];
#pragma unroll
        for (int k = 0; k < 16; ++k) { ex[k] = __expf(tk_val(bk[k], 255u) - top); den += ex[k]; }
        const float rd = 1.f / den;
#pragma unroll
        for (int k = 0; k < 16; ++k) { const unsigned c = 255u - (bk[k] & 255u); const unsigned e0 = 127u - (tk_sel16(t0, c >> 4) & 127u), e1 = 127u - (tk_sel16(t1, c & 15u) & 127u);
            PIDX[(size_t)t * 128 + h * 16 + k] = (int)(e0 * 128u + e1); PG[(size_t)t * 128 + h * 16 + k] = ex[k] * rd; }
    }
}
__device__ __forceinline__ void ph_peer_experts(const Args& a, int layer, float* outf, bf16_t* outb, const float* g, const float* bta, LAS float* wsm  , const WI& w) {
    unsigned char* ws = a.ws; const float* HF = (const float*)(ws + WS_HF);
    const unsigned char* U4 = ws + WS_U8 + (size_t)layer * 16384 * 2048; const unsigned char* V4 = ws + WS_V8 + (size_t)layer * 16384 * 2048;
    const unsigned short* US = (const unsigned short*)(ws + WS_U8 + 64 * MiB) + (size_t)layer * 16384 * 64; const unsigned short* VS = (const unsigned short*)(ws + WS_V8 + 64 * MiB) + (size_t)layer * 16384 * 64;
    const int* PIDX = (const int*)(ws + WS_PIDX); const float* PG = (const float*)(ws + WS_PGATE);
    const int lane = w.lane;
    for (int t = w.gw; t < T; t += w.ngw) {
        const float* hrow = HF + (size_t)t * DM + 32 * lane;
        const int idx0 = PIDX[(size_t)t * 128 + lane], idx1 = PIDX[(size_t)t * 128 + 64 + lane];
        const float g0 = PG[(size_t)t * 128 + lane], g1 = PG[(size_t)t * 128 + 64 + lane];
        LDS_WAIT();
#define PE_LOAD(BUF, SB, TBL, STB, kb_) do { const int iv_ = ((kb_) & 64) ? idx1 : idx0; \
            _Pragma("unroll") for (int q_ = 0; q_ < 4; ++q_) { const int e_ = __builtin_amdgcn_readlane(iv_, ((kb_) + q_) & 63); const u32x4* r_ = (const u32x4*)(TBL + (size_t)e_ * 2048 + 16 * lane); \
                BUF[q_][0] = r_[0]; BUF[q_][1] = r_[64]; SB[q_] = STB[(size_t)e_ * 64 + lane]; } } while (0)
#define PE_SCALE(sb_, i_) __builtin_amdgcn_exp2f((float)((int)(((sb_) >> (8 * (i_))) & 255u) - 128) * 0.125f)
#define PE_DOT(BUF, SB, Z, zo_) do { _Pragma("unroll") for (int q_ = 0; q_ < 4; ++q_) { float zq_ = 0.f; \
            _Pragma("unroll") for (int i_ = 0; i_ < 2; ++i_) { f32x2 acc_ = {0.f, 0.f}; \
                _Pragma("unroll") for (int d_ = 0; d_ < 4; ++d_) { \
                    acc_ = __builtin_elementwise_fma(__builtin_amdgcn_cvt_scalef32_pk_f32_fp4(BUF[q_][i_][d_], 1.0f, 0), x[16 * i_ + 4 * d_ + 0], acc_); \
                    acc_ = __builtin_elementwise_fma(__builtin_amdgcn_cvt_scalef32_pk_f32_fp4(BUF[q_][i_][d_], 1.0f, 1), x[16 * i_ + 4 * d_ + 1], acc_); \
                    acc_ = __builtin_elementwise_fma(__builtin_amdgcn_cvt_scalef32_pk_f32_fp4(BUF[q_][i_][d_], 1.0f, 2), x[16 * i_ + 4 * d_ + 2], acc_); \
                    acc_ = __builtin_elementwise_fma(__builtin_amdgcn_cvt_scalef32_pk_f32_fp4(BUF[q_][i_][d_], 1.0f, 3), x[16 * i_ + 4 * d_ + 3], acc_); } \
                zq_ = fmaf(PE_SCALE((unsigned)SB[q_], i_), acc_.x + acc_.y, zq_); } \
            Z[(zo_) + q_] = zq_; } } while (0)
#define PE_AXPY(BUF, SB, kb_) do { _Pragma("unroll") for (int q_ = 0; q_ < 4; ++q_) { const float wt_ = wsm[(kb_) + q_]; \
            _Pragma("unroll") for (int i_ = 0; i_ < 2; ++i_) { const float ws_ = wt_ * PE_SCALE((unsigned)SB[q_], i_); const f32x2 wt2_ = {ws_, ws_}; \
                _Pragma("unroll") for (int d_ = 0; d_ < 4; ++d_) { \
                    y[16 * i_ + 4 * d_ + 0] = __builtin_elementwise_fma(__builtin_amdgcn_cvt_scalef32_pk_f32_fp4(BUF[q_][i_][d_], 1.0f, 0), wt2_, y[16 * i_ + 4 * d_ + 0]); \
                    y[16 * i_ + 4 * d_ + 1] = __builtin_elementwise_fma(__builtin_amdgcn_cvt_scalef32_pk_f32_fp4(BUF[q_][i_][d_], 1.0f, 1), wt2_, y[16 * i_ + 4 * d_ + 1]); \
                    y[16 * i_ + 4 * d_ + 2] = __builtin_elementwise_fma(__builtin_amdgcn_cvt_scalef32_pk_f32_fp4(BUF[q_][i_][d_], 1.0f, 2), wt2_, y[16 * i_ + 4 * d_ + 2]); \
                    y[16 * i_ + 4 * d_ + 3] = __builtin_elementwise_fma(__builtin_amdgcn_cvt_scalef32_pk_f32_fp4(BUF[q_][i_][d_], 1.0f, 3), wt2_, y[16 * i_ + 4 * d_ + 3]); } } \
            __builtin_amdgcn_sched_barrier(0); } } while (0)
#define PE_SB() __builtin_amdgcn_sched_barrier(0)
        u32x4 bA[4][2], bB[4][2]; unsigned short sA[4], sB[4];
        {
            f32x2 x[32];
#pragma unroll
            for (int i = 0; i < 2; ++i)
#pragma unroll
                for (int q = 0; q < 8; ++q) { const f32x4 v = *(const f32x4*)(hrow + 2048 * i + 4 * q); x[16 * i + 2 * q] = (f32x2){v.x, v.y}; x[16 * i + 2 * q + 1] = (f32x2){v.z, v.w}; }
            PE_LOAD(bA, sA, U4, US, 0); PE_SB();
#pragma unroll 1
            for (int k0 = 0; k0 < 128; k0 += 8) {
                const int iv = (k0 & 64) ? idx1 : idx0; const float gv = (k0 & 64) ? g1 : g0;
                float z[8];
                PE_LOAD(bB, sB, U4, US, k0 + 4); PE_SB(); PE_DOT(bA, sA, z, 0); PE_SB();
                PE_LOAD(bA, sA, U4, US, (k0 + 8) & 127); PE_SB(); PE_DOT(bB, sB, z, 4); PE_SB();
                float r4[4], r2[2], r1;
#pragma unroll
                for (int i = 0; i < 4; ++i) { const float keep = (lane & 32) ? z[i + 4] : z[i], send = (lane & 32) ? z[i] : z[i + 4]; r4[i] = keep + __shfl_xor(send, 32); }
#pragma unroll
                for (int i = 0; i < 2; ++i) { const float keep = (lane & 16) ? r4[i + 2] : r4[i], send = (lane & 16) ? r4[i] : r4[i + 2]; r2[i] = keep + __shfl_xor(send, 16); }
                { const float keep = (lane & 8) ? r2[1] : r2[0], send = (lane & 8) ? r2[0] : r2[1]; r1 = keep + __shfl_xor(send, 8); }
                r1 += __shfl_xor(r1, 4); r1 += __shfl_xor(r1, 2); r1 += __shfl_xor(r1, 1);
                const int q = lane >> 3; const float gt_ = __shfl(gv, (k0 + q) & 63);
                if ((lane & 7) == 0) { const float zz = r1; const float act = 0.5f * zz * (1.f + erff(zz * 0.70710678118654752f)); wsm[k0 + q] = act * gt_; }
            }
        }
        LDS_WAIT();
        f32x2 y[32];
#pragma unroll
        for (int i = 0; i < 32; ++i) y[i] = (f32x2){0.f, 0.f};
        PE_LOAD(bA, sA, V4, VS, 0); PE_SB();
#pragma unroll 1
        for (int k0 = 0; k0 < 128; k0 += 8) {
            PE_LOAD(bB, sB, V4, VS, k0 + 4); PE_SB(); PE_AXPY(bA, sA, k0); PE_SB();
            PE_LOAD(bA, sA, V4, VS, (k0 + 8) & 127); PE_SB(); PE_AXPY(bB, sB, k0 + 4); PE_SB();
        }
#undef PE_LOAD
#undef PE_SCALE
#undef PE_DOT
#undef PE_AXPY
#undef PE_SB
        const float* hrow2 = hrow; asm volatile("" : "+v"(hrow2));
        float s = 0.f;
#pragma unroll
        for (int i = 0; i < 2; ++i)
#pragma unroll
            for (int q = 0; q < 8; ++q) { const f32x4 v = *(const f32x4*)(hrow2 + 2048 * i + 4 * q);
                y[16 * i + 2 * q].x += ALPHA * v.x; y[16 * i + 2 * q].y += ALPHA * v.y; y[16 * i + 2 * q + 1].x += ALPHA * v.z; y[16 * i + 2 * q + 1].y += ALPHA * v.w;
                if ((q & 3) == 3) __builtin_amdgcn_sched_barrier(0); }
#pragma unroll
        for (int i = 0; i < 32; ++i) s += y[i].x + y[i].y;
        const float mean = wave_sum(s) * (1.f / DM); float s2 = 0.f;
#pragma unroll
        for (int i = 0; i < 32; ++i) { y[i].x -= mean; y[i].y -= mean; s2 += y[i].x * y[i].x + y[i].y * y[i].y; }
        const float rstd = 1.f / sqrtf(wave_sum(s2) * (1.f / DM) + LN_EPS);
#pragma unroll
        for (int i = 0; i < 2; ++i)
#pragma unroll
            for (int q = 0; q < 8; ++q) { const int c = 2048 * i + 32 * lane + 4 * q;
                const f32x4 gg = *(const f32x4*)(g + c), bb = *(const f32x4*)(bta + c); f32x4 o;
                o.x = y[16 * i + 2 * q].x * rstd * gg.x + bb.x; o.y = y[16 * i + 2 * q].y * rstd * gg.y + bb.y; o.z = y[16 * i + 2 * q + 1].x * rstd * gg.z + bb.z; o.w = y[16 * i + 2 * q + 1].y * rstd * gg.w + bb.w;
                *(f32x4*)(outf + (size_t)t * DM + c) = o;
                if (outb) { u32x2 p; p.x = pk2(o.x, o.y); p.y = pk2(o.z, o.w); *(u32x2*)(outb + (size_t)t * DM + c) = p; }
                if (q & 1) __builtin_amdgcn_sched_barrier(0); }
    }
}

__device__ __forceinline__ void ph_attn_l0(const Args& a, LAS unsigned char* lds, const WI& w) {
    for (int pr = w.bid; pr < 256; pr += w.nblk) { const int bh = pr >> 3, x = pr & 7;
        for (int pass = 0; pass < 2; ++pass) fa::attn_unit<1>(a, 0, lds, bh >> 4, bh & 15, pass ? 15 - x : x); }
    for (int u = w.bid; u < 512; u += w.nblk) { const int bh = u >> 4; fa::attn_unit<0>(a, 0, lds, bh >> 4, bh & 15, u & 15); }
}
__device__ __forceinline__ void ph_attn_l1(const Args& a, LAS unsigned char* lds, const WI& w) {
    for (int pr = w.bid; pr < 256; pr += w.nblk) { const int bh = pr >> 3, x = pr & 7;
        for (int pass = 0; pass < 2; ++pass) fa::attn_unit<2>(a, 1, lds, bh >> 4, bh & 15, pass ? 15 - x : x); }
    for (int pr = w.bid; pr < 256; pr += w.nblk) { const int bh = pr >> 3, x = pr & 7;
        for (int pass = 0; pass < 2; ++pass) fa::attn_unit<3>(a, 1, lds, bh >> 4, bh & 15, pass ? 15 - x : x); }
}
__device__ __forceinline__ void ph_attn_mem(const Args& a, int layer, LAS unsigned char* lds, const WI& w) {
    for (int u = w.bid; u < 128; u += w.nblk) { const int bh = u >> 4; fa::attn_unit<4>(a, layer, lds, bh >> 2, bh & 3, u & 15); }
}

__global__ void __launch_bounds__(512, 2) mega(Args a) {
    extern __shared__ __attribute__((aligned(16))) unsigned char lds_raw[];
    LAS unsigned char* lds = (LAS unsigned char*)lds_raw;
    WI w; w.tid = threadIdx.x; w.lane = w.tid & 63; w.wave = __builtin_amdgcn_readfirstlane(w.tid >> 6);
    w.bid = blockIdx.x; w.nblk = gridDim.x; w.gw = w.bid * 8 + w.wave; w.ngw = w.nblk * 8;
    unsigned char* ws = a.ws;
    volatile LAS unsigned* misc = (volatile LAS unsigned*)(lds + LDS_MISC);
    if (w.tid < 4) misc[w.tid] = 0u;
    __syncthreads();
    XcdBarrier bar; bar.bar = (unsigned*)(ws + WS_CTL) + 4096; bar.x = 0; bar.st = misc;
#if !MK_PER_PHASE
    bar = xcd_barrier_post((unsigned*)(ws + WS_CTL) + 4096, misc);
#endif
    const int lo = a.ph_lo, hi = a.ph_hi;
#define IN(k) (lo <= (k) && (k) < hi)
#if MK_PER_PHASE
#define SEAM(k) do { } while (0)
#else
#define SEAM(k) do { if (IN(k) && IN((k) + 1)) xcd_barrier(bar); } while (0)
#endif
    LAS float* wlds = (LAS float*)(lds + w.wave * 16384);
    bf16_t* XB = (bf16_t*)(ws + WS_XB); float* HF = (float*)(ws + WS_HF); float* RES = (float*)(ws + WS_RES); bf16_t* PROJ = (bf16_t*)(ws + WS_PROJ);
    bf16_t* ATT = (bf16_t*)(ws + WS_ATT); float* SMALL = (float*)(ws + WS_SMALL);

#define FAST_GEMM(EPI_T, Aptr, lda_, Btptr, ldb_, M_, N_, K_, nz_, zA_, zB_, EPI_OBJ) do { \
        pg8::Gemm g_{Aptr, Btptr, M_, N_, K_, lda_, ldb_, zA_, zB_, nz_}; pg8::StaticOrder S_; S_.init(M_, N_, nz_, w.nblk, w.bid); \
        pg8::gemm_phase<EPI_T, pg8::StaticOrder>(lds, g_, S_, EPI_OBJ); } while (0)
    if (IN(0)) { ph_convert(a, lds, w); if (PROBE_DUP == 0) ph_convert(a, lds, w); }
    SEAM(0);
    if (IN(1)) {
        FAST_GEMM(pg8::EpiBf16, XB, DM, (const bf16_t*)(ws + WS_W_AB_IN), DM, T, AB_MAIN, DM, 1, 0, 0, (pg8::EpiBf16{PROJ, AB_MAIN, nullptr}));
        FAST_GEMM(pg8::EpiF32, XB, DM, (const bf16_t*)(ws + WS_W_AB_IN) + (size_t)AB_MAIN * DM, DM, T, 256, 512, 8, 512, 512, (pg8::EpiF32{(float*)(ws + WS_MQP), 256, (long)T * 256}));
        FAST_GEMM(pg8::EpiF32, (const bf16_t*)(ws + WS_MEMB), DM, (const bf16_t*)(ws + WS_W_MEM_KV), DM, 512, 2048, 256, 16, 256, 256, (pg8::EpiF32{(float*)(ws + WS_SCORE), 2048, (long)512 * 2048}));
    }
    SEAM(1);
    if (IN(2)) { ph_l0_stats(a, w);
        { const float* part = (const float*)(ws + WS_SCORE); bf16_t* KVM = (bf16_t*)(ws + WS_KVM);
          for (size_t i = ((size_t)w.gw * 64 + w.lane) * 4; i < (size_t)512 * 2048; i += (size_t)w.ngw * 64 * 4) { f32x4 s = {0.f, 0.f, 0.f, 0.f};
#pragma unroll
              for (int z = 0; z < 16; ++z) s += *(const f32x4*)(part + (size_t)z * 512 * 2048 + i);
              const int m = (int)(i >> 11), n = (int)(i & 2047); u32x2 p; p.x = pk2(s.x, s.y); p.y = pk2(s.z, s.w);
              *(u32x2*)(KVM + ((size_t)(n >> 10) * 512 + m) * 1024 + (n & 1023)) = p; } } }
    SEAM(2);
    if (IN(3)) {
        const float* rsq = (const float*)(ws + WS_RSQ); const float* rskv = (const float*)(ws + WS_RSKV);
        bf16_t* QB = (bf16_t*)(ws + WS_QB); bf16_t* KVB = (bf16_t*)(ws + WS_KVB);
        FAST_GEMM(pg8::EpiBf16, PROJ + 6144, AB_MAIN, (const bf16_t*)(ws + WS_W_UQ), 1536, T, 3072, 1536, 1, 0, 0, (pg8::EpiBf16{QB, 3072, rsq}));
        FAST_GEMM(pg8::EpiBf16, PROJ + 7680, AB_MAIN, (const bf16_t*)(ws + WS_W_UKV), 512, T, 4096, 512, 1, 0, 0, (pg8::EpiBf16{KVB, 4096, rskv}));
    }
    SEAM(3);
    if (IN(4)) ph_l0_qrope(a, w);
    SEAM(4);
    if (IN(5)) { ph_attn_l0(a, lds, w); if (PROBE_DUP == 5) ph_attn_l0(a, lds, w); }
    SEAM(5);
    if (IN(6)) { const float* X = a.in[I_X];
        FAST_GEMM(pg8::EpiResid, ATT, DM, (const bf16_t*)(ws + WS_W_AB_OUT), DM, T, DM, DM, 1, 0, 0, (pg8::EpiResid{X, RES, DM})); }
    SEAM(6);
    if (IN(7)) ln_rows(RES, a.in[I_LN_G] + 0 * DM, a.in[I_LN_B] + 0 * DM, HF, XB, w);
    SEAM(7);

#define MEM_PEER_PHASES(L, P0_, LAST)                                                                                                                         \
    if (IN(P0_)) { FAST_GEMM(pg8::EpiF32, XB, DM, (const bf16_t*)(ws + WS_W_MEM_Q) + (size_t)(L) * 512 * DM, DM, T, 512, 1024, 4, 1024, 1024,                    \
                             (pg8::EpiF32{(float*)(ws + WS_MQP), 512, (long)T * 512})); }                                                                       \
    SEAM(P0_);                                                                                                                                                  \
    if (IN(P0_ + 1)) ph_attn_mem(a, (L), lds, w);                                                                                                               \
    SEAM(P0_ + 1);                                                                                                                                              \
    if (IN(P0_ + 2)) { FAST_GEMM(pg8::EpiResid, (const bf16_t*)(ws + WS_MEMO), 512, (const bf16_t*)(ws + WS_W_MEM_O) + (size_t)(L) * DM * 512, 512, T, DM, 512, 1, 0, 0, \
                                 (pg8::EpiResid{HF, RES, DM})); }                                                                                               \
    SEAM(P0_ + 2);                                                                                                                                              \
    if (IN(P0_ + 3)) ln_rows(RES, a.in[I_LN_G] + ((L) * 3 + 1) * DM, a.in[I_LN_B] + ((L) * 3 + 1) * DM, HF, XB, w);                                             \
    SEAM(P0_ + 3);                                                                                                                                              \
    if (IN(P0_ + 4)) { FAST_GEMM(pg8::EpiF32, (const bf16_t*)(ws + WS_W_PEER) + (size_t)(L) * 2048 * DM, DM, XB, DM, 2048, T, DM, 1, 0, 0,                     \
                                 (pg8::EpiF32{(float*)(ws + WS_PSCORE), T, 0})); }                                                                              \
    SEAM(P0_ + 4);                                                                                                                                              \
    if (IN(P0_ + 5)) { ph_peer_topk(a, w); if (PROBE_DUP == 27 && (LAST)) ph_peer_topk(a, w); }                                                                 \
    SEAM(P0_ + 5);                                                                                                                                              \
    if (IN(P0_ + 6)) { ph_peer_experts(a, (L), (LAST) ? a.out : HF, (LAST) ? (bf16_t*)nullptr : XB, a.in[I_LN_G] + ((L) * 3 + 2) * DM, a.in[I_LN_B] + ((L) * 3 + 2) * DM, wlds, w); \
        if (PROBE_DUP == 28 && (LAST)) ph_peer_experts(a, (L), a.out, (bf16_t*)nullptr, a.in[I_LN_G] + ((L) * 3 + 2) * DM, a.in[I_LN_B] + ((L) * 3 + 2) * DM, wlds, w); } \
    if (!(LAST)) SEAM(P0_ + 6);

    MEM_PEER_PHASES(0, 8, false)

    if (IN(15)) {
        FAST_GEMM(pg8::EpiBf16, XB, DM, (const bf16_t*)(ws + WS_W_CD_IN), DM, T, CD_MAIN, DM, 1, 0, 0, (pg8::EpiBf16{PROJ, CD_MAIN, nullptr}));
        FAST_GEMM(pg8::EpiF32, XB, DM, (const bf16_t*)(ws + WS_W_CD_IN) + (size_t)CD_MAIN * DM, DM, T, 256, 512, 8, 512, 512, (pg8::EpiF32{(float*)(ws + WS_MQP), 256, (long)T * 256}));
    }
    SEAM(15);
    if (IN(16)) ph_l1_elem(a, wlds, w);
    SEAM(16);
    if (IN(17)) { ph_l1_scan(a, (LAS float*)(lds + LDS_MISC + 64), w); ph_l1_index(a, lds, w); if (PROBE_DUP == 17) ph_l1_index(a, lds, w); }
    SEAM(17);
    if (IN(18)) { ph_l1_select(a, w); if (PROBE_DUP == 18) ph_l1_select(a, w); }
    SEAM(18);
    if (IN(19)) { ph_attn_l1(a, lds, w); if (PROBE_DUP == 19) ph_attn_l1(a, lds, w); }
    SEAM(19);
    if (IN(20)) { FAST_GEMM(pg8::EpiResid, ATT, DM, (const bf16_t*)(ws + WS_W_CD_OUT), DM, T, DM, DM, 1, 0, 0, (pg8::EpiResid{HF, RES, DM})); }
    SEAM(20);
    if (IN(21)) ln_rows(RES, a.in[I_LN_G] + 3 * DM, a.in[I_LN_B] + 3 * DM, HF, XB, w);
    SEAM(21);
    MEM_PEER_PHASES(1, 22, true)
#undef IN
#undef SEAM
}

extern "C" void kernel_launch(void* const* d_in, const int* in_sizes, int n_in, void* d_out, int out_size, void* d_ws, size_t ws_size, hipStream_t stream) {
    static int grid = 0;
    if (grid == 0) {
        if (n_in != 21 || out_size != T * DM || ws_size < WS_END) { fprintf(stderr, "kernel_launch: unexpected shapes (n_in %d out %d ws %zu need %zu)\n", n_in, out_size, ws_size, (size_t)WS_END); grid = -1; return; }
        int dev = 0, cus = 0, per_cu = 0;
        if (hipGetDevice(&dev) != hipSuccess || hipDeviceGetAttribute(&cus, hipDeviceAttributeMultiprocessorCount, dev) != hipSuccess) { grid = -1; return; }
        if (hipFuncSetAttribute((const void*)mega, hipFuncAttributeMaxDynamicSharedMemorySize, LDS_BYTES) != hipSuccess) { fprintf(stderr, "kernel_launch: hipFuncSetAttribute failed\n"); grid = -1; return; }
        if (hipOccupancyMaxActiveBlocksPerMultiprocessor(&per_cu, (const void*)mega, 512, LDS_BYTES) != hipSuccess || per_cu < 1) { fprintf(stderr, "kernel_launch: occupancy query says %d\n", per_cu); }
        (void)hipGetLastError();
        grid = cus;
    }
    if (grid < 0) return;
    (void)hipMemsetAsync((char*)d_ws + WS_CTL, 0, CTL_BYTES, stream);
    Args a{};
    for (int i = 0; i < 21; ++i) a.in[i] = (const float*)d_in[i];
    a.out = (float*)d_out; a.ws = (unsigned char*)d_ws;
#if MK_PER_PHASE
    for (int p = 0; p < NPHASE; ++p) { a.ph_lo = p; a.ph_hi = p + 1; hipLaunchKernelGGL(mega, dim3(grid), dim3(512), LDS_BYTES, stream, a); }
#else
    a.ph_lo = 0; a.ph_hi = NPHASE;
    hipLaunchKernelGGL(mega, dim3(grid), dim3(512), LDS_BYTES, stream, a);
#endif
}
```

Measured before the change: 5.912 ms.

## Keep residual stream in bf16, vectorize rope, add sched barriers and early-exit topk

Drops the fp32 copy of the hidden state (HF/RES): residual epilogues, LayerNorm rows and the PEER expert phase now read and write bf16 only, which cuts memory traffic in several phases. It also vectorizes the rope passes to 8-element u32x4 loads, inserts scheduling barriers in the attention softmax loops, and exits the radix top-k threshold search early once exactly 256 keys pass. Holding the residual in bf16 loses precision across the DeepNorm sublayers. One probe macro is added as well.

```diff
diff --git a/kernel.hip b/kernel.hip
--- a/kernel.hip
+++ b/kernel.hip
@@ -14,6 +14,9 @@
 
 #ifndef PROBE_DUP
 #define PROBE_DUP -1
+#endif
+#ifndef PROBE_EXTRA_PHASE
+#define PROBE_EXTRA_PHASE -1
 #endif
 #ifndef MK_PER_PHASE
 #define MK_PER_PHASE 0
@@ -193,18 +196,22 @@
     }
 };
 struct EpiResid {
-    static constexpr bool PERM = false;
-    const float* base; float* out; int ldc;
+    static constexpr bool PERM = true;
+    const bf16_t* base; bf16_t* out; int ldc;
     __device__ __forceinline__ void operator()(const f32x4 (&acc)[2][2][4][2], const Unit& u, int wr, int wc, int fr, int fq) const {
-        const int row0 = u.pm * BM + wr * 64 + fr, col0 = u.pn * BM + wc * 32 + 4 * fq;
+        const int row0 = u.pm * BM + wr * 64 + fr, col0 = u.pn * BM + wc * 32 + 8 * fq;
 #pragma unroll
         for (int ai = 0; ai < 2; ++ai)
 #pragma unroll
             for (int m = 0; m < 4; ++m) { const size_t off = (size_t)(row0 + ai * HALF + m * 16) * ldc + col0;
 #pragma unroll
-                for (int bj = 0; bj < 2; ++bj)
-#pragma unroll
-                    for (int n = 0; n < 2; ++n) { const f32x4 bs = *(const f32x4*)(base + off + bj * HALF + n * 16); *(f32x4*)(out + off + bj * HALF + n * 16) = bs * ALPHA + acc[ai][bj][m][n]; }
+                for (int bj = 0; bj < 2; ++bj) { const u32x4 bs = *(const u32x4*)(base + off + bj * HALF); const f32x4 v0 = acc[ai][bj][m][0], v1 = acc[ai][bj][m][1];
+                    u32x4 wv;
+                    wv.x = cvt_pk_bf16(fmaf(ALPHA, __uint_as_float(bs.x << 16), v0[0]), fmaf(ALPHA, __uint_as_float(bs.x & 0xffff0000u), v0[1]));
+                    wv.y = cvt_pk_bf16(fmaf(ALPHA, __uint_as_float(bs.y << 16), v0[2]), fmaf(ALPHA, __uint_as_float(bs.y & 0xffff0000u), v0[3]));
+                    wv.z = cvt_pk_bf16(fmaf(ALPHA, __uint_as_float(bs.z << 16), v1[0]), fmaf(ALPHA, __uint_as_float(bs.z & 0xffff0000u), v1[1]));
+                    wv.w = cvt_pk_bf16(fmaf(ALPHA, __uint_as_float(bs.w << 16), v1[2]), fmaf(ALPHA, __uint_as_float(bs.w & 0xffff0000u), v1[3]));
+                    *(u32x4*)(out + off + bj * HALF) = wv; }
                 asm volatile("" ::: "memory"); }
     }
 };
@@ -479,24 +486,25 @@
     }
 }
 
-__device__ __forceinline__ void ln_rows(const float* src, const float* g, const float* b, float* dstf, bf16_t* dstb, const WI& w) {
+__device__ __forceinline__ void ln_rows(const bf16_t* src, const float* g, const float* b, bf16_t* dstb, const WI& w) {
     for (int m = w.gw; m < T; m += w.ngw) {
-        const f32x4* xr = (const f32x4*)(src + (size_t)m * DM) + w.lane;
-        f32x4 v[16]; float s = 0.f;
-#pragma unroll
-        for (int j = 0; j < 16; ++j) { v[j] = xr[64 * j]; s += (v[j].x + v[j].y) + (v[j].z + v[j].w); }
+        const u32x4* xr = (const u32x4*)(src + (size_t)m * DM) + w.lane;
+        float v[64]; float s = 0.f;
+#pragma unroll
+        for (int j = 0; j < 8; ++j) { const u32x4 x = xr[64 * j];
+#pragma unroll
+            for (int e = 0; e < 4; ++e) { v[8 * j + 2 * e] = __uint_as_float(x[e] << 16); v[8 * j + 2 * e + 1] = __uint_as_float(x[e] & 0xffff0000u); s += v[8 * j + 2 * e] + v[8 * j + 2 * e + 1]; } }
         const float mean = wave_sum(s) * (1.f / DM); float s2 = 0.f;
 #pragma unroll
-        for (int j = 0; j < 16; ++j) { v[j] = v[j] - mean; s2 += (v[j].x * v[j].x + v[j].y * v[j].y) + (v[j].z * v[j].z + v[j].w * v[j].w); }
+        for (int i = 0; i < 64; ++i) { v[i] -= mean; s2 += v[i] * v[i]; }
         const float rstd = 1.f / sqrtf(wave_sum(s2) * (1.f / DM) + LN_EPS);
 #pragma unroll
-        for (int j = 0; j < 16; ++j) {
-            const int c = 4 * w.lane + 256 * j;
-            const f32x4 gg = *(const f32x4*)(g + c), bb = *(const f32x4*)(b + c);
-            const f32x4 o = v[j] * rstd * gg + bb;
-            *(f32x4*)(dstf + (size_t)m * DM + c) = o;
-            if (dstb) { u32x2 p; p.x = pk2(o.x, o.y); p.y = pk2(o.z, o.w); *(u32x2*)(dstb + (size_t)m * DM + c) = p; }
-        }
+        for (int j = 0; j < 8; ++j) { const int c = 8 * w.lane + 512 * j;
+            const f32x4 g0 = *(const f32x4*)(g + c), g1 = *(const f32x4*)(g + c + 4), b0 = *(const f32x4*)(b + c), b1 = *(const f32x4*)(b + c + 4);
+            u32x4 p;
+            p.x = pk2(v[8 * j + 0] * rstd * g0.x + b0.x, v[8 * j + 1] * rstd * g0.y + b0.y); p.y = pk2(v[8 * j + 2] * rstd * g0.z + b0.z, v[8 * j + 3] * rstd * g0.w + b0.w);
+            p.z = pk2(v[8 * j + 4] * rstd * g1.x + b1.x, v[8 * j + 5] * rstd * g1.y + b1.y); p.w = pk2(v[8 * j + 6] * rstd * g1.z + b1.z, v[8 * j + 7] * rstd * g1.w + b1.w);
+            *(u32x4*)(dstb + (size_t)m * DM + c) = p; }
     }
 }
 
@@ -705,13 +713,15 @@
 #pragma unroll
                     for (int r = 0; r < 16; ++r) { const int c = (r & 3) + 8 * (r >> 2);
                         int i0 = dq - c; i0 = i0 < -256 ? -256 : (i0 > 256 ? 256 : i0); int i1 = dq - c - 32; i1 = i1 < -256 ? -256 : (i1 > 256 ? 256 : i1);
-                        p0[r] = fmaf(p0[r], C2, relb[i0 + 256]); p1[r] = fmaf(p1[r], C2, relb[i1 + 256]); } }
+                        p0[r] = fmaf(p0[r], C2, relb[i0 + 256]); p1[r] = fmaf(p1[r], C2, relb[i1 + 256]);
+                        if ((r & 3) == 3) __builtin_amdgcn_sched_barrier(0); } }
             } else if (MODE == 3) {
                 LAS const float* cs = csl + buf * 64 + 4 * hi;
 #pragma unroll
                 for (int q4 = 0; q4 < 4; ++q4) { const f32x4 c0 = *(LAS const f32x4*)(cs + 8 * q4), c1 = *(LAS const f32x4*)(cs + 32 + 8 * q4);
 #pragma unroll
-                    for (int e = 0; e < 4; ++e) { p0[4 * q4 + e] = fmaf(p0[4 * q4 + e], C2, ctl - c0[e]); p1[4 * q4 + e] = fmaf(p1[4 * q4 + e], C2, ctl - c1[e]); } }
+                    for (int e = 0; e < 4; ++e) { p0[4 * q4 + e] = fmaf(p0[4 * q4 + e], C2, ctl - c0[e]); p1[4 * q4 + e] = fmaf(p1[4 * q4 + e], C2, ctl - c1[e]); }
+                    __builtin_amdgcn_sched_barrier(0); }
                 if (kbp + 63 > qlo) { const int dq = row - kbp - 4 * hi;
 #pragma unroll
                     for (int r = 0; r < 16; ++r) { const int c = (r & 3) + 8 * (r >> 2); if (dq - c < 0) p0[r] = NEG; if (dq - c - 32 < 0) p1[r] = NEG; } }
@@ -728,7 +738,8 @@
 #pragma unroll
                 for (int r = 0; r < 16; ++r) { const float al = wsc[crow(r, hi)];
 #pragma unroll
-                    for (int d_ = 0; d_ < 4; ++d_) o[d_][r] *= al; }
+                    for (int d_ = 0; d_ < 4; ++d_) o[d_][r] *= al;
+                    if ((r & 3) == 3) __builtin_amdgcn_sched_barrier(0); }
                 LDS_WAIT(); }
             pv_tile(o, vbase + buf * SHM_V, pa0, pa1, pa2, pa3);
         }
@@ -749,6 +760,17 @@
 }
 
 __device__ __forceinline__ void rope_pair(float& x1, float& x2, float cs, float sn) { const float a = x1 * cs - x2 * sn, b = x2 * cs + x1 * sn; x1 = a; x2 = b; }
+__device__ __forceinline__ void rope8(u32x4& x1, u32x4& x2, const float* tab) {
+    const f32x4 t0 = *(const f32x4*)tab, t1 = *(const f32x4*)(tab + 4), t2 = *(const f32x4*)(tab + 8), t3 = *(const f32x4*)(tab + 12);
+    const float cs[8] = {t0.x, t0.z, t1.x, t1.z, t2.x, t2.z, t3.x, t3.z}, sn[8] = {t0.y, t0.w, t1.y, t1.w, t2.y, t2.w, t3.y, t3.w};
+    float a[8], b[8];
+#pragma unroll
+    for (int e = 0; e < 4; ++e) { a[2 * e] = __uint_as_float(x1[e] << 16); a[2 * e + 1] = __uint_as_float(x1[e] & 0xffff0000u); b[2 * e] = __uint_as_float(x2[e] << 16); b[2 * e + 1] = __uint_as_float(x2[e] & 0xffff0000u); }
+#pragma unroll
+    for (int e = 0; e < 8; ++e) { const float p = a[e] * cs[e] - b[e] * sn[e], q = b[e] * cs[e] + a[e] * sn[e]; a[e] = p; b[e] = q; }
+#pragma unroll
+    for (int e = 0; e < 4; ++e) { x1[e] = pk2(a[2 * e], a[2 * e + 1]); x2[e] = pk2(b[2 * e], b[2 * e + 1]); }
+}
 __device__ __forceinline__ void ph_l0_stats(const Args& a, const WI& w) {
     unsigned char* ws = a.ws; const bf16_t* P = (const bf16_t*)(ws + WS_PROJ);
     const float* r64 = (const float*)(ws + WS_ROPE64);
@@ -774,11 +796,12 @@
 }
 __device__ __forceinline__ void ph_l0_qrope(const Args& a, const WI& w) {
     unsigned char* ws = a.ws; bf16_t* Q = (bf16_t*)(ws + WS_QB); const float* r64 = (const float*)(ws + WS_ROPE64);
+    const int h = w.lane >> 2, ch = w.lane & 3;
     for (int t = w.gw; t < T; t += w.ngw) {
-        const int sp = t & (SEQ - 1);
-        for (int e = w.lane; e < 16 * 32; e += 64) { const int h = e >> 5, i = e & 31; bf16_t* q = Q + (size_t)t * 3072 + h * 192 + 128;
-            float x1 = bf2f(q[i]), x2 = bf2f(q[i + 32]); rope_pair(x1, x2, r64[((size_t)sp * 32 + i) * 2], r64[((size_t)sp * 32 + i) * 2 + 1]);
-            q[i] = (bf16_t)f2bf(x1); q[i + 32] = (bf16_t)f2bf(x2); }
+        const int sp = t & (SEQ - 1); bf16_t* q = Q + (size_t)t * 3072 + h * 192 + 128 + ch * 8;
+        u32x4 x1 = *(const u32x4*)q, x2 = *(const u32x4*)(q + 32);
+        rope8(x1, x2, r64 + ((size_t)sp * 32 + ch * 8) * 2);
+        *(u32x4*)q = x1; *(u32x4*)(q + 32) = x2;
     }
 }
 __device__ __forceinline__ void ph_l1_elem(const Args& a, LAS float* sml  , const WI& w) {
@@ -786,12 +809,15 @@
     const float* r128 = (const float*)(ws + WS_ROPE128); const float* r64 = (const float*)(ws + WS_ROPE64);
     for (int t = w.gw; t < T; t += w.ngw) {
         const int b = t / SEQ, sp = t - b * SEQ; bf16_t* row = P + (size_t)t * CD_MAIN;
-        for (int e = w.lane; e < 20 * 64; e += 64) { const int h = e >> 6, i = e & 63; bf16_t* q = row + h * 128;
-            float x1 = bf2f(q[i]), x2 = bf2f(q[i + 64]); rope_pair(x1, x2, r128[((size_t)sp * 64 + i) * 2], r128[((size_t)sp * 64 + i) * 2 + 1]);
-            q[i] = (bf16_t)f2bf(x1); q[i + 64] = (bf16_t)f2bf(x2); }
-        for (int e = w.lane; e < 32 * 32; e += 64) { const int h = e >> 5, i = e & 31; bf16_t* q = row + 3072 + h * 64;
-            float x1 = bf2f(q[i]), x2 = bf2f(q[i + 32]); rope_pair(x1, x2, r64[((size_t)sp * 32 + i) * 2], r64[((size_t)sp * 32 + i) * 2 + 1]);
-            q[i] = (bf16_t)f2bf(x1); q[i + 32] = (bf16_t)f2bf(x2); }
+        u32x4 xa[5], xb[5]; bf16_t* qp[5]; const float* tp[5]; bool on[5];
+#pragma unroll
+        for (int p = 0; p < 3; ++p) { const int e = w.lane + 64 * p; on[p] = e < 160; const int h = e >> 3, ch = e & 7; qp[p] = row + h * 128 + ch * 8; tp[p] = r128 + ((size_t)sp * 64 + ch * 8) * 2;
+            if (on[p]) { xa[p] = *(const u32x4*)qp[p]; xb[p] = *(const u32x4*)(qp[p] + 64); } }
+#pragma unroll
+        for (int p = 3; p < 5; ++p) { const int e = w.lane + 64 * (p - 3); on[p] = true; const int h = e >> 2, ch = e & 3; qp[p] = row + 3072 + h * 64 + ch * 8; tp[p] = r64 + ((size_t)sp * 32 + ch * 8) * 2;
+            xa[p] = *(const u32x4*)qp[p]; xb[p] = *(const u32x4*)(qp[p] + 32); }
+#pragma unroll
+        for (int p = 0; p < 5; ++p) if (on[p]) { rope8(xa[p], xb[p], tp[p]); *(u32x4*)qp[p] = xa[p]; *(u32x4*)(qp[p] + (p < 3 ? 64 : 32)) = xb[p]; }
         const float* smp = (const float*)(ws + WS_MQP) + (size_t)t * 256;
         float smv0 = 0.f, smv1 = 0.f;
 #pragma unroll
@@ -908,7 +934,7 @@
             for (int bit = 31; bit >= 0; --bit) { const unsigned cand = thr | (1u << bit); int cnt = 0;
 #pragma unroll
                 for (int j = 0; j < 64; ++j) cnt += (key[j] >= cand) ? 1 : 0;
-                cnt = wave_sum_i(cnt); if (cnt >= 256) thr = cand; }
+                cnt = wave_sum_i(cnt); if (cnt >= 256) thr = cand; if (cnt == 256) break; }
         }
         unsigned lo = 0u, hi = 0u;
 #pragma unroll
@@ -964,13 +990,13 @@
     }
 }
 __device__ __forceinline__ void ph_peer_experts(const Args& a, int layer, float* outf, bf16_t* outb, const float* g, const float* bta, LAS float* wsm  , const WI& w) {
-    unsigned char* ws = a.ws; const float* HF = (const float*)(ws + WS_HF);
+    unsigned char* ws = a.ws; const bf16_t* XBh = (const bf16_t*)(ws + WS_XB);
     const unsigned char* U4 = ws + WS_U8 + (size_t)layer * 16384 * 2048; const unsigned char* V4 = ws + WS_V8 + (size_t)layer * 16384 * 2048;
     const unsigned short* US = (const unsigned short*)(ws + WS_U8 + 64 * MiB) + (size_t)layer * 16384 * 64; const unsigned short* VS = (const unsigned short*)(ws + WS_V8 + 64 * MiB) + (size_t)layer * 16384 * 64;
     const int* PIDX = (const int*)(ws + WS_PIDX); const float* PG = (const float*)(ws + WS_PGATE);
     const int lane = w.lane;
     for (int t = w.gw; t < T; t += w.ngw) {
-        const float* hrow = HF + (size_t)t * DM + 32 * lane;
+        const bf16_t* hrow = XBh + (size_t)t * DM + 32 * lane;
         const int idx0 = PIDX[(size_t)t * 128 + lane], idx1 = PIDX[(size_t)t * 128 + 64 + lane];
         const float g0 = PG[(size_t)t * 128 + lane], g1 = PG[(size_t)t * 128 + 64 + lane];
         LDS_WAIT();
@@ -1002,7 +1028,9 @@
 #pragma unroll
             for (int i = 0; i < 2; ++i)
 #pragma unroll
-                for (int q = 0; q < 8; ++q) { const f32x4 v = *(const f32x4*)(hrow + 2048 * i + 4 * q); x[16 * i + 2 * q] = (f32x2){v.x, v.y}; x[16 * i + 2 * q + 1] = (f32x2){v.z, v.w}; }
+                for (int q = 0; q < 4; ++q) { const u32x4 v = *(const u32x4*)(hrow + 2048 * i + 8 * q);
+#pragma unroll
+                    for (int e = 0; e < 4; ++e) x[16 * i + 4 * q + e] = (f32x2){__uint_as_float(v[e] << 16), __uint_as_float(v[e] & 0xffff0000u)}; }
             PE_LOAD(bA, sA, U4, US, 0); PE_SB();
 #pragma unroll 1
             for (int k0 = 0; k0 < 128; k0 += 8) {
@@ -1036,14 +1064,14 @@
 #undef PE_DOT
 #undef PE_AXPY
 #undef PE_SB
-        const float* hrow2 = hrow; asm volatile("" : "+v"(hrow2));
+        const bf16_t* hrow2 = hrow; asm volatile("" : "+v"(hrow2));
         float s = 0.f;
 #pragma unroll
         for (int i = 0; i < 2; ++i)
 #pragma unroll
-            for (int q = 0; q < 8; ++q) { const f32x4 v = *(const f32x4*)(hrow2 + 2048 * i + 4 * q);
-                y[16 * i + 2 * q].x += ALPHA * v.x; y[16 * i + 2 * q].y += ALPHA * v.y; y[16 * i + 2 * q + 1].x += ALPHA * v.z; y[16 * i + 2 * q + 1].y += ALPHA * v.w;
-                if ((q & 3) == 3) __builtin_amdgcn_sched_barrier(0); }
+            for (int q = 0; q < 4; ++q) { const u32x4 v = *(const u32x4*)(hrow2 + 2048 * i + 8 * q);
+#pragma unroll
+                for (int e = 0; e < 4; ++e) { y[16 * i + 4 * q + e].x += ALPHA * __uint_as_float(v[e] << 16); y[16 * i + 4 * q + e].y += ALPHA * __uint_as_float(v[e] & 0xffff0000u); } }
 #pragma unroll
         for (int i = 0; i < 32; ++i) s += y[i].x + y[i].y;
         const float mean = wave_sum(s) * (1.f / DM); float s2 = 0.f;
@@ -1056,7 +1084,7 @@
             for (int q = 0; q < 8; ++q) { const int c = 2048 * i + 32 * lane + 4 * q;
                 const f32x4 gg = *(const f32x4*)(g + c), bb = *(const f32x4*)(bta + c); f32x4 o;
                 o.x = y[16 * i + 2 * q].x * rstd * gg.x + bb.x; o.y = y[16 * i + 2 * q].y * rstd * gg.y + bb.y; o.z = y[16 * i + 2 * q + 1].x * rstd * gg.z + bb.z; o.w = y[16 * i + 2 * q + 1].y * rstd * gg.w + bb.w;
-                *(f32x4*)(outf + (size_t)t * DM + c) = o;
+                if (outf) *(f32x4*)(outf + (size_t)t * DM + c) = o;
                 if (outb) { u32x2 p; p.x = pk2(o.x, o.y); p.y = pk2(o.z, o.w); *(u32x2*)(outb + (size_t)t * DM + c) = p; }
                 if (q & 1) __builtin_amdgcn_sched_barrier(0); }
     }
@@ -1098,7 +1126,7 @@
 #define SEAM(k) do { if (IN(k) && IN((k) + 1)) xcd_barrier(bar); } while (0)
 #endif
     LAS float* wlds = (LAS float*)(lds + w.wave * 16384);
-    bf16_t* XB = (bf16_t*)(ws + WS_XB); float* HF = (float*)(ws + WS_HF); float* RES = (float*)(ws + WS_RES); bf16_t* PROJ = (bf16_t*)(ws + WS_PROJ);
+    bf16_t* XB = (bf16_t*)(ws + WS_XB); bf16_t* RES = (bf16_t*)(ws + WS_RES); bf16_t* PROJ = (bf16_t*)(ws + WS_PROJ);
     bf16_t* ATT = (bf16_t*)(ws + WS_ATT); float* SMALL = (float*)(ws + WS_SMALL);
 
 #define FAST_GEMM(EPI_T, Aptr, lda_, Btptr, ldb_, M_, N_, K_, nz_, zA_, zB_, EPI_OBJ) do { \
@@ -1131,10 +1159,10 @@
     SEAM(4);
     if (IN(5)) { ph_attn_l0(a, lds, w); if (PROBE_DUP == 5) ph_attn_l0(a, lds, w); }
     SEAM(5);
-    if (IN(6)) { const float* X = a.in[I_X];
-        FAST_GEMM(pg8::EpiResid, ATT, DM, (const bf16_t*)(ws + WS_W_AB_OUT), DM, T, DM, DM, 1, 0, 0, (pg8::EpiResid{X, RES, DM})); }
+    if (IN(6)) {
+        FAST_GEMM(pg8::EpiResid, ATT, DM, (const bf16_t*)(ws + WS_W_AB_OUT), DM, T, DM, DM, 1, 0, 0, (pg8::EpiResid{XB, RES, DM})); }
     SEAM(6);
-    if (IN(7)) ln_rows(RES, a.in[I_LN_G] + 0 * DM, a.in[I_LN_B] + 0 * DM, HF, XB, w);
+    if (IN(7)) ln_rows(RES, a.in[I_LN_G] + 0 * DM, a.in[I_LN_B] + 0 * DM, XB, w);
     SEAM(7);
 
 #define MEM_PEER_PHASES(L, P0_, LAST)                                                                                                                         \
@@ -1144,16 +1172,16 @@
     if (IN(P0_ + 1)) ph_attn_mem(a, (L), lds, w);                                                                                                               \
     SEAM(P0_ + 1);                                                                                                                                              \
     if (IN(P0_ + 2)) { FAST_GEMM(pg8::EpiResid, (const bf16_t*)(ws + WS_MEMO), 512, (const bf16_t*)(ws + WS_W_MEM_O) + (size_t)(L) * DM * 512, 512, T, DM, 512, 1, 0, 0, \
-                                 (pg8::EpiResid{HF, RES, DM})); }                                                                                               \
+                                 (pg8::EpiResid{XB, RES, DM})); }                                                                                               \
     SEAM(P0_ + 2);                                                                                                                                              \
-    if (IN(P0_ + 3)) ln_rows(RES, a.in[I_LN_G] + ((L) * 3 + 1) * DM, a.in[I_LN_B] + ((L) * 3 + 1) * DM, HF, XB, w);                                             \
+    if (IN(P0_ + 3)) ln_rows(RES, a.in[I_LN_G] + ((L) * 3 + 1) * DM, a.in[I_LN_B] + ((L) * 3 + 1) * DM, XB, w);                                             \
     SEAM(P0_ + 3);                                                                                                                                              \
     if (IN(P0_ + 4)) { FAST_GEMM(pg8::EpiF32, (const bf16_t*)(ws + WS_W_PEER) + (size_t)(L) * 2048 * DM, DM, XB, DM, 2048, T, DM, 1, 0, 0,                     \
                                  (pg8::EpiF32{(float*)(ws + WS_PSCORE), T, 0})); }                                                                              \
     SEAM(P0_ + 4);                                                                                                                                              \
     if (IN(P0_ + 5)) { ph_peer_topk(a, w); if (PROBE_DUP == 27 && (LAST)) ph_peer_topk(a, w); }                                                                 \
     SEAM(P0_ + 5);                                                                                                                                              \
-    if (IN(P0_ + 6)) { ph_peer_experts(a, (L), (LAST) ? a.out : HF, (LAST) ? (bf16_t*)nullptr : XB, a.in[I_LN_G] + ((L) * 3 + 2) * DM, a.in[I_LN_B] + ((L) * 3 + 2) * DM, wlds, w); \
+    if (IN(P0_ + 6)) { ph_peer_experts(a, (L), (LAST) ? a.out : (float*)nullptr, (LAST) ? (bf16_t*)nullptr : XB, a.in[I_LN_G] + ((L) * 3 + 2) * DM, a.in[I_LN_B] + ((L) * 3 + 2) * DM, wlds, w); \
         if (PROBE_DUP == 28 && (LAST)) ph_peer_experts(a, (L), a.out, (bf16_t*)nullptr, a.in[I_LN_G] + ((L) * 3 + 2) * DM, a.in[I_LN_B] + ((L) * 3 + 2) * DM, wlds, w); } \
     if (!(LAST)) SEAM(P0_ + 6);
 
@@ -1172,9 +1200,9 @@
     SEAM(18);
     if (IN(19)) { ph_attn_l1(a, lds, w); if (PROBE_DUP == 19) ph_attn_l1(a, lds, w); }
     SEAM(19);
-    if (IN(20)) { FAST_GEMM(pg8::EpiResid, ATT, DM, (const bf16_t*)(ws + WS_W_CD_OUT), DM, T, DM, DM, 1, 0, 0, (pg8::EpiResid{HF, RES, DM})); }
+    if (IN(20)) { FAST_GEMM(pg8::EpiResid, ATT, DM, (const bf16_t*)(ws + WS_W_CD_OUT), DM, T, DM, DM, 1, 0, 0, (pg8::EpiResid{XB, RES, DM})); }
     SEAM(20);
-    if (IN(21)) ln_rows(RES, a.in[I_LN_G] + 3 * DM, a.in[I_LN_B] + 3 * DM, HF, XB, w);
+    if (IN(21)) ln_rows(RES, a.in[I_LN_G] + 3 * DM, a.in[I_LN_B] + 3 * DM, XB, w);
     SEAM(21);
     MEM_PEER_PHASES(1, 22, true)
 #undef IN
@@ -1198,7 +1226,8 @@
     for (int i = 0; i < 21; ++i) a.in[i] = (const float*)d_in[i];
     a.out = (float*)d_out; a.ws = (unsigned char*)d_ws;
 #if MK_PER_PHASE
-    for (int p = 0; p < NPHASE; ++p) { a.ph_lo = p; a.ph_hi = p + 1; hipLaunchKernelGGL(mega, dim3(grid), dim3(512), LDS_BYTES, stream, a); }
+    for (int p = 0; p < NPHASE; ++p) { a.ph_lo = p; a.ph_hi = p + 1; hipLaunchKernelGGL(mega, dim3(grid), dim3(512), LDS_BYTES, stream, a);
+        if (p == PROBE_EXTRA_PHASE) hipLaunchKernelGGL(mega, dim3(grid), dim3(512), LDS_BYTES, stream, a); }
 #else
     a.ph_lo = 0; a.ph_hi = NPHASE;
     hipLaunchKernelGGL(mega, dim3(grid), dim3(512), LDS_BYTES, stream, a);
```

After: 5.507 ms. 1.07x faster.
